# Performance work log

Measured on AMD Instinct MI355X. Metric: run time of the kernel, lower is better.

The kernel has to match this reference:

```python
"""Hybrid interleaved decoder trunk: DEPTH pre-RMSNorm residual layers whose token mixer
cycles (layer i uses mixer i mod 3) retention -> chunked causal gMLP -> forgetting attention,
each followed by a dense SwiGLU FFN. All mixers are causal.

Inputs: x (BATCH, SEQ, D_MODEL) float32, positions (BATCH, SEQ) int32, and per-mixer
parameter stacks whose leading axis counts the layers that use that mixer.
Output: (BATCH, SEQ, D_MODEL).
"""
import jax
import jax.numpy as jnp
from jax import lax

D_MODEL = 2048
BATCH = 2
SEQ = 4096
DEPTH = 4

N_MIXERS = 3
CHUNK = 128
EPS = 1e-6

RET_HEADS = 8
RET_DK = D_MODEL // RET_HEADS
RET_DV = 2 * D_MODEL // RET_HEADS
RET_IN = 2 * RET_HEADS * RET_DK + 2 * RET_HEADS * RET_DV
ROPE_BASE = 10000.0

GMLP_DFFN = 6 * D_MODEL
GMLP_HALF = GMLP_DFFN // 2
GMLP_GROUPS = 8
GMLP_GW = GMLP_HALF // GMLP_GROUPS

FOX_HEADS = 16
FOX_HD = D_MODEL // FOX_HEADS
FOX_IN = 4 * FOX_HEADS * FOX_HD + FOX_HEADS

FFN_HIDDEN = -(-8 * D_MODEL // (3 * 256)) * 256

N_RET = (DEPTH + N_MIXERS - 1) // N_MIXERS
N_GMLP = (DEPTH + N_MIXERS - 2) // N_MIXERS
N_FOX = DEPTH // N_MIXERS


def rms_norm(x, g):
    xf = x.astype(jnp.float32)
    y = xf * lax.rsqrt(jnp.mean(xf * xf, axis=-1, keepdims=True) + EPS)
    return (y * g.astype(jnp.float32)).astype(x.dtype)


def standardize(x):
    xf = x.astype(jnp.float32)
    xc = xf - jnp.mean(xf, axis=-1, keepdims=True)
    return xc * lax.rsqrt(jnp.mean(xc * xc, axis=-1, keepdims=True) + EPS)


def rotary(t, positions):
    half = t.shape[-1] // 2
    inv_freq = ROPE_BASE ** (-jnp.arange(half, dtype=jnp.float32) / half)
    ang = positions.astype(jnp.float32)[:, :, None, None] * inv_freq
    cos, sin = jnp.cos(ang), jnp.sin(ang)
    t1, t2 = t[..., :half], t[..., half:]
    return jnp.concatenate([t1 * cos - t2 * sin, t2 * cos + t1 * sin], axis=-1)


def retention_mixer(h, positions, w_in, gn_g, w_out):
    """Multi-scale retention, chunkwise-recurrent form."""
    f32 = jnp.float32
    B, S, _ = h.shape
    H, dk, dv, C = RET_HEADS, RET_DK, RET_DV, CHUNK
    nc = S // C
    proj = h @ w_in
    q, k, v, g = jnp.split(proj, [H * dk, 2 * H * dk, 2 * H * dk + H * dv], axis=-1)
    q = rotary(q.astype(f32).reshape(B, S, H, dk), positions)
    k = rotary(k.astype(f32).reshape(B, S, H, dk), positions) * (dk ** -0.5)
    v = v.astype(f32).reshape(B, S, H, dv)

    def to_chunks(t):
        return t.reshape(B, nc, C, H, t.shape[-1]).transpose(1, 0, 3, 2, 4)

    log_gamma = jnp.log1p(-jnp.exp2(-5.0 - jnp.arange(H, dtype=f32)))
    idx = jnp.arange(C, dtype=f32)
    dist = idx[:, None] - idx[None, :]
    decay_in = jnp.where(dist >= 0,
                         jnp.exp(jnp.maximum(dist, 0.0)[None] * log_gamma[:, None, None]),
                         0.0)
    q_decay = jnp.exp((idx + 1.0)[None, :] * log_gamma[:, None])[..., None]
    k_decay = jnp.exp((C - 1.0 - idx)[None, :] * log_gamma[:, None])[..., None]
    chunk_decay = jnp.exp(C * log_gamma)[:, None, None]

    def step(state, xs):
        qi, ki, vi = xs
        scores = jnp.einsum('bhnd,bhmd->bhnm', qi, ki) * decay_in
        inner = jnp.einsum('bhnm,bhme->bhne', scores, vi)
        cross = jnp.einsum('bhnd,bhde->bhne', qi, state) * q_decay
        state = state * chunk_decay + jnp.einsum('bhmd,bhme->bhde', ki * k_decay, vi)
        return state, inner + cross

    state0 = jnp.zeros((B, H, dk, dv), f32)
    _, o = lax.scan(step, state0, (to_chunks(q), to_chunks(k), to_chunks(v)))
    o = o.transpose(1, 0, 3, 2, 4).reshape(B, S, H, dv)
    o = standardize(o).reshape(B, S, H * dv) * gn_g.astype(f32)
    y = jax.nn.silu(g.astype(f32)) * o
    return y.astype(h.dtype) @ w_out


def gmlp_mixer(h, w_in, ln_g, ln_b, w_s, b_s, w_out):
    """Spatial gating u * (W_s v + b) with causal 128x128 W_s per channel group, per chunk."""
    f32 = jnp.float32
    B, S, _ = h.shape
    G, gw, C = GMLP_GROUPS, GMLP_GW, CHUNK
    nc = S // C
    z = jax.nn.gelu(h @ w_in, approximate=False)
    u, v = jnp.split(z, 2, axis=-1)
    v = (standardize(v) * ln_g.astype(f32) + ln_b.astype(f32)).astype(h.dtype)
    v = v.reshape(B, nc, C, G, gw)
    w_causal = jnp.tril(w_s)
    mixed = jnp.einsum('gts,bnsgc->bntgc', w_causal, v) + b_s.T[None, None, :, :, None]
    y = u * mixed.reshape(B, S, GMLP_HALF)
    return y @ w_out


def fox_mixer(h, w_in, b_f, qn_g, kn_g, w_out):
    """Forgetting attention: softmax(q.k/sqrt(d) + c_t - c_s), c = cumsum log sigmoid forget gate."""
    f32 = jnp.float32
    B, S, _ = h.shape
    H, hd, C = FOX_HEADS, FOX_HD, CHUNK
    D = H * hd
    nb = S // C
    proj = h @ w_in
    q, k, v, g, f_logit = jnp.split(proj, [D, 2 * D, 3 * D, 4 * D], axis=-1)
    q = rms_norm(q.reshape(B, S, H, hd), qn_g).astype(f32)
    k = rms_norm(k.reshape(B, S, H, hd), kn_g).astype(f32)
    v = v.reshape(B, S, H, hd).astype(f32)
    log_f = jax.nn.log_sigmoid(f_logit.astype(f32) + b_f.astype(f32))
    c = jnp.cumsum(log_f, axis=1)
    scale = hd ** -0.5
    q_blocks = q.reshape(B, nb, C, H, hd).transpose(1, 0, 3, 2, 4)
    c_blocks = c.reshape(B, nb, C, H).transpose(1, 0, 3, 2)
    k_all = k.transpose(0, 2, 1, 3)
    v_all = v.transpose(0, 2, 1, 3)
    c_keys = c.transpose(0, 2, 1)
    key_pos = jnp.arange(S)

    def attend_block(args):
        qi, ci, bi = args
        q_pos = bi * C + jnp.arange(C)
        logits = (jnp.einsum('bhqd,bhkd->bhqk', qi, k_all) * scale
                  + (ci[..., :, None] - c_keys[:, :, None, :]))
        logits = jnp.where(key_pos[None, :] <= q_pos[:, None], logits, -jnp.inf)
        p = jax.nn.softmax(logits, axis=-1)
        return jnp.einsum('bhqk,bhkd->bhqd', p, v_all)

    o = lax.map(attend_block, (q_blocks, c_blocks, jnp.arange(nb)))
    o = o.transpose(1, 0, 3, 2, 4).reshape(B, S, D)
    y = jax.nn.sigmoid(g.astype(f32)) * o
    return y.astype(h.dtype) @ w_out


def swiglu(h, w_gate, w_up, w_down):
    return (jax.nn.silu(h @ w_gate) * (h @ w_up)) @ w_down


def _normal(key, shape, scale):
    return jax.random.normal(key, shape, jnp.float32) * scale


def setup_inputs(seed: int = 0) -> dict:
    key = jax.random.key(seed)
    ks = jax.random.split(key, 24)
    D = D_MODEL
    out_scale = (2.0 * DEPTH) ** -0.5
    return {
        "x": _normal(ks[0], (BATCH, SEQ, D), 1.0),
        "positions": jnp.broadcast_to(jnp.arange(SEQ, dtype=jnp.int32), (BATCH, SEQ)),
        "mix_norm_g": 1.0 + _normal(ks[1], (DEPTH, D), 0.1),
        "ffn_norm_g": 1.0 + _normal(ks[2], (DEPTH, D), 0.1),
        "ret_w_in": _normal(ks[3], (N_RET, D, RET_IN), D ** -0.5),
        "ret_gn_g": 1.0 + _normal(ks[4], (N_RET, RET_HEADS * RET_DV), 0.1),
        "ret_w_out": _normal(ks[5], (N_RET, RET_HEADS * RET_DV, D), (RET_HEADS * RET_DV) ** -0.5 * out_scale),
        "gmlp_w_in": _normal(ks[6], (N_GMLP, D, GMLP_DFFN), D ** -0.5),
        "gmlp_ln_g": 1.0 + _normal(ks[7], (N_GMLP, GMLP_HALF), 0.1),
        "gmlp_ln_b": _normal(ks[8], (N_GMLP, GMLP_HALF), 0.1),
        "gmlp_w_s": _normal(ks[9], (N_GMLP, GMLP_GROUPS, CHUNK, CHUNK), 0.5 * CHUNK ** -0.5),
        "gmlp_b_s": 1.0 + _normal(ks[10], (N_GMLP, GMLP_GROUPS, CHUNK), 0.1),
        "gmlp_w_out": _normal(ks[11], (N_GMLP, GMLP_HALF, D), GMLP_HALF ** -0.5 * out_scale),
        "fox_w_in": _normal(ks[12], (N_FOX, D, FOX_IN), D ** -0.5),
        "fox_b_f": jax.random.uniform(ks[13], (N_FOX, FOX_HEADS), jnp.float32, 1.0, 5.0),
        "fox_qn_g": 1.0 + _normal(ks[14], (N_FOX, FOX_HD), 0.1),
        "fox_kn_g": 1.0 + _normal(ks[15], (N_FOX, FOX_HD), 0.1),
        "fox_w_out": _normal(ks[16], (N_FOX, D, D), D ** -0.5 * out_scale),
        "ffn_w_gate": _normal(ks[17], (DEPTH, D, FFN_HIDDEN), D ** -0.5),
        "ffn_w_up": _normal(ks[18], (DEPTH, D, FFN_HIDDEN), D ** -0.5),
        "ffn_w_down": _normal(ks[19], (DEPTH, FFN_HIDDEN, D), FFN_HIDDEN ** -0.5 * out_scale),
    }


def reference(x, positions, mix_norm_g, ffn_norm_g,
              ret_w_in, ret_gn_g, ret_w_out,
              gmlp_w_in, gmlp_ln_g, gmlp_ln_b, gmlp_w_s, gmlp_b_s, gmlp_w_out,
              fox_w_in, fox_b_f, fox_qn_g, fox_kn_g, fox_w_out,
              ffn_w_gate, ffn_w_up, ffn_w_down):
    for i in range(DEPTH):
        kind, j = i % N_MIXERS, i // N_MIXERS
        h = rms_norm(x, mix_norm_g[i])
        if kind == 0:
            y = retention_mixer(h, positions, ret_w_in[j], ret_gn_g[j], ret_w_out[j])
        elif kind == 1:
            y = gmlp_mixer(h, gmlp_w_in[j], gmlp_ln_g[j], gmlp_ln_b[j],
                           gmlp_w_s[j], gmlp_b_s[j], gmlp_w_out[j])
        else:
            y = fox_mixer(h, fox_w_in[j], fox_b_f[j], fox_qn_g[j], fox_kn_g[j], fox_w_out[j])
        x = x + y
        h = rms_norm(x, ffn_norm_g[i])
        x = x + swiglu(h, ffn_w_gate[i], ffn_w_up[i], ffn_w_down[i])
    return x
```

## Files before the change

### kernel.hip

```cpp
#include <hip/hip_runtime.h>
#include <cstdio>
#include <cstdint>
#include <cmath>
namespace pg8 {
#define PG8_LAS __attribute__((address_space(3)))
typedef unsigned short bf16_t;
typedef short bf16x8 __attribute__((ext_vector_type(8)));
typedef float f32x4 __attribute__((ext_vector_type(4)));
typedef unsigned u32x4 __attribute__((ext_vector_type(4)));
constexpr int BM = 256, BK = 64, HALF = 128, HTB = HALF * BK * 2  , STAGE_BYTES = 8 * HTB, NXCD = 8, WGM = 8;

__host__ __device__ __forceinline__ int lds_byte(int r, int c) { const int st = (r >> 4) * 2 + (c >> 5), rr = r & 15, cc = c & 31, ob = rr * 64 + cc * 2; return st * 1024 + (ob ^ (((ob >> 9) & 1) << 5)); }
__host__ __device__ __forceinline__ void stage_rc(int b, int& R, int& C) { const int st = b / 1024, sb = b % 1024, swz = sb ^ (((sb >> 9) & 1) << 5); R = (st >> 1) * 16 + swz / 64; C = (st & 1) * 32 + (swz % 64) / 2; }
__host__ __device__ __forceinline__ int perm32(int rho) { const int n = rho >> 4, i = rho & 15; return 8 * (i >> 2) + 4 * n + (i & 3); }

struct Unit { int pm, pn; };
struct Gemm { const bf16_t* A; const bf16_t* Bt; int M, N, K; };

struct StaticOrder {
    int nM, nN, nwg, G, c;
    __host__ __device__ void init(int M, int N, int G_, int c_) { nM = M / BM; nN = N / BM; nwg = nM * nN; G = G_; c = c_; }
    __host__ __device__ bool next(int i, Unit& u) const {
        const long L = (long)i * G + c; if (L >= nwg) return false;
        int wgid = (int)L; { const int q = nwg / NXCD, r = nwg % NXCD, xcd = wgid % NXCD, off = wgid / NXCD; wgid = (xcd < r ? xcd * (q + 1) : r * (q + 1) + (xcd - r) * q) + off; }
        const int nig = WGM * nN, gid = wgid / nig, fm = gid * WGM, gsz = (nM - fm) < WGM ? (nM - fm) : WGM;
        u.pm = fm + ((wgid % nig) % gsz); u.pn = (wgid % nig) / gsz; return true;
    }
    __device__ __forceinline__ void a_ready(const Unit&) const {}
    __device__ __forceinline__ void done(const Unit&) const {}
};

__device__ __forceinline__ unsigned cvt_pk_bf16(float lo, float hi) { unsigned r; asm volatile("v_cvt_pk_bf16_f32 %0, %1, %2" : "=v"(r) : "v"(lo), "v"(hi)); return r; }
typedef float f32x2 __attribute__((ext_vector_type(2)));
__device__ __forceinline__ f32x2 gelu_pk(f32x2 v) {
    const f32x2 av = __builtin_elementwise_abs(v), d = av * 0.2316418882f + 1.0f;
    f32x2 t; t.x = __builtin_amdgcn_rcpf(d.x); t.y = __builtin_amdgcn_rcpf(d.y);
    f32x2 q = t * 0.5307027145f + (-0.7265760135f); q = q * t + 0.7107068705f; q = q * t + (-0.142248368f); q = q * t + 0.127414796f; q = q * t;
    const f32x2 s = (v * v) * (-0.72134752044f);
    f32x2 e; e.x = __builtin_amdgcn_exp2f(s.x); e.y = __builtin_amdgcn_exp2f(s.y);
    const f32x2 m = v * (q * e), r = v - m;
    f32x2 o; o.x = v.x < 0.f ? m.x : r.x; o.y = v.y < 0.f ? m.y : r.y; return o;
}

typedef float f32x2v __attribute__((ext_vector_type(2)));
typedef __bf16 bf16x2v __attribute__((ext_vector_type(2)));
__device__ __forceinline__ unsigned cvtpk(float lo, float hi) { f32x2v v = {lo, hi}; bf16x2v b = __builtin_convertvector(v, bf16x2v); return __builtin_bit_cast(unsigned, b); }
__device__ __forceinline__ u32x4 pack8(const f32x4 a, const f32x4 b) { u32x4 w; w.x = cvtpk(a[0], a[1]); w.y = cvtpk(a[2], a[3]); w.z = cvtpk(b[0], b[1]); w.w = cvtpk(b[2], b[3]); return w; }
__device__ __forceinline__ float fast_sigmoid(float x) { return __builtin_amdgcn_rcpf(1.0f + __builtin_amdgcn_exp2f(-1.44269504f * x)); }

struct EpiRes {
    static constexpr bool PERM = false, AFTER_DRAIN = false;
    const float* base; float* out; int ldc;
    __device__ __forceinline__ void operator()(const f32x4 (&acc)[2][2][4][2], const Unit& u, int wr, int wc, int fr, int fq) const {
        const int row0 = u.pm * BM + wr * 64 + fr, col0 = u.pn * BM + wc * 32 + 4 * fq;
#pragma unroll
        for (int ai = 0; ai < 2; ++ai)
#pragma unroll
            for (int m = 0; m < 4; ++m) { const size_t off = (size_t)(row0 + ai * HALF + m * 16) * ldc + col0;
#pragma unroll
                for (int bj = 0; bj < 2; ++bj)
#pragma unroll
                    for (int n = 0; n < 2; ++n) { const f32x4 bs = *(const f32x4*)(base + off + bj * HALF + n * 16); *(f32x4*)(out + off + bj * HALF + n * 16) = bs + acc[ai][bj][m][n]; }
                if (m & 1) asm volatile("" ::: "memory"); }
    }
};
struct EpiSwiglu {
    static constexpr bool PERM = true, AFTER_DRAIN = false;
    bf16_t* O; int ldc;
    __device__ __forceinline__ void operator()(const f32x4 (&acc)[2][2][4][2], const Unit& u, int wr, int wc, int fr, int fq) const {
        const int row0 = u.pm * BM + wr * 64 + fr, col0 = u.pn * HALF + wc * 32 + 8 * fq;
#pragma unroll
        for (int ai = 0; ai < 2; ++ai)
#pragma unroll
            for (int m = 0; m < 4; ++m) { bf16_t* rowp = O + (size_t)(row0 + ai * HALF + m * 16) * ldc + col0;
                f32x4 v0, v1;
#pragma unroll
                for (int j = 0; j < 4; ++j) { const float g0 = acc[ai][0][m][0][j], g1 = acc[ai][0][m][1][j];
                    v0[j] = g0 * fast_sigmoid(g0) * acc[ai][1][m][0][j]; v1[j] = g1 * fast_sigmoid(g1) * acc[ai][1][m][1][j]; }
                *(u32x4*)rowp = pack8(v0, v1); }
    }
};

struct EpiSwigluProbe {
    static constexpr bool PERM = true, AFTER_DRAIN = false;
    bf16_t* O; int never;
    __device__ __forceinline__ void operator()(const f32x4 (&acc)[2][2][4][2], const Unit& u, int wr, int wc, int fr, int fq) const {
        if (never) {
#pragma unroll
        for (int ai = 0; ai < 2; ++ai)
#pragma unroll
            for (int m = 0; m < 4; ++m) { bf16_t* rowp = O + (size_t)(u.pm * BM + wr * 64 + fr + ai * HALF + m * 16) * 5632 + u.pn * HALF + wc * 32 + 8 * fq;
                *(u32x4*)rowp = pack8(acc[ai][0][m][0] + acc[ai][1][m][0], acc[ai][0][m][1] + acc[ai][1][m][1]); } }
    }
};
struct EpiRetIn {
    static constexpr bool PERM = true, AFTER_DRAIN = false;
    bf16_t *q, *k, *v, *g; const float *cs, *sn;
    __device__ __forceinline__ void operator()(const f32x4 (&acc)[2][2][4][2], const Unit& u, int wr, int wc, int fr, int fq) const {
        const int pn = u.pn, ci = wc * 32 + 8 * fq;
#pragma unroll
        for (int ai = 0; ai < 2; ++ai)
#pragma unroll
            for (int m = 0; m < 4; ++m) {
                const int row = u.pm * BM + ai * HALF + wr * 64 + m * 16 + fr, b = row >> 12, s = row & 4095;
                if (pn < 16) {
                    const int h = pn & 7; const float sc = pn < 8 ? 1.0f : 0.0625f;
                    bf16_t* dst = (pn < 8 ? q : k) + ((size_t)((b * 8 + h) * 4096 + s)) * 256 + ci;
                    f32x4 o1[2], o2[2];
#pragma unroll
                    for (int n = 0; n < 2; ++n) { const f32x4 c4 = *(const f32x4*)(cs + (size_t)row * 128 + ci + 4 * n), s4 = *(const f32x4*)(sn + (size_t)row * 128 + ci + 4 * n);
                        const f32x4 x1 = acc[ai][0][m][n], x2 = acc[ai][1][m][n];
                        o1[n] = (x1 * c4 - x2 * s4) * sc; o2[n] = (x2 * c4 + x1 * s4) * sc; }
                    *(u32x4*)dst = pack8(o1[0], o1[1]); *(u32x4*)(dst + 128) = pack8(o2[0], o2[1]);
                } else if (pn < 32) {
                    const int t = pn - 16, h = t >> 1, hf = t & 1;
                    bf16_t* dst = v + ((size_t)((b * 8 + h) * 4096 + s)) * 512 + hf * 256 + ci;
                    *(u32x4*)dst = pack8(acc[ai][0][m][0], acc[ai][0][m][1]); *(u32x4*)(dst + 128) = pack8(acc[ai][1][m][0], acc[ai][1][m][1]);
                } else {
                    bf16_t* dst = g + (size_t)row * 4096 + (pn - 32) * 256 + ci;
                    *(u32x4*)dst = pack8(acc[ai][0][m][0], acc[ai][0][m][1]); *(u32x4*)(dst + 128) = pack8(acc[ai][1][m][0], acc[ai][1][m][1]);
                }
            }
    }
};
struct EpiGeluUV {
    static constexpr bool PERM = true, AFTER_DRAIN = false;
    bf16_t *uo, *vo; f32x2v* part;
    __device__ __forceinline__ void operator()(const f32x4 (&acc)[2][2][4][2], const Unit& u, int wr, int wc, int fr, int fq) const {
        const bool isv = u.pn >= 24; const int ct = isv ? u.pn - 24 : u.pn; bf16_t* dstb = isv ? vo : uo;
#pragma unroll
        for (int ai = 0; ai < 2; ++ai)
#pragma unroll
            for (int m = 0; m < 4; ++m) {
                const int row = u.pm * BM + ai * HALF + wr * 64 + m * 16 + fr;
                bf16_t* dst = dstb + (size_t)row * 6144 + ct * 256 + wc * 32 + 8 * fq;
                float s = 0.f, ss = 0.f;
#pragma unroll
                for (int bj = 0; bj < 2; ++bj) { const f32x4 v0 = acc[ai][bj][m][0], v1 = acc[ai][bj][m][1];
                    const f32x2 a = gelu_pk((f32x2){v0[0], v0[1]}), b = gelu_pk((f32x2){v0[2], v0[3]}), c = gelu_pk((f32x2){v1[0], v1[1]}), d = gelu_pk((f32x2){v1[2], v1[3]});
                    const f32x4 z0 = {a.x, a.y, b.x, b.y}, z1 = {c.x, c.y, d.x, d.y};
                    *(u32x4*)(dst + bj * HALF) = pack8(z0, z1);
                    s += (z0[0] + z0[1]) + (z0[2] + z0[3]) + (z1[0] + z1[1]) + (z1[2] + z1[3]);
                    ss += (z0[0] * z0[0] + z0[1] * z0[1]) + (z0[2] * z0[2] + z0[3] * z0[3]) + (z1[0] * z1[0] + z1[1] * z1[1]) + (z1[2] * z1[2] + z1[3] * z1[3]); }
                if (isv) { s += __shfl_xor(s, 16); s += __shfl_xor(s, 32); ss += __shfl_xor(ss, 16); ss += __shfl_xor(ss, 32);
                    if (fq == 0) part[((size_t)row * 24 + ct) * 4 + wc] = (f32x2v){s, ss}; }
            }
    }
};
struct EpiFoxIn {
    static constexpr bool PERM = true, AFTER_DRAIN = false;
    bf16_t* O; size_t stride;
    __device__ __forceinline__ void operator()(const f32x4 (&acc)[2][2][4][2], const Unit& u, int wr, int wc, int fr, int fq) const {
        const int t = u.pn >> 3; bf16_t* base = O + (size_t)t * stride + (u.pn & 7) * 256 + wc * 32 + 8 * fq;
#pragma unroll
        for (int ai = 0; ai < 2; ++ai)
#pragma unroll
            for (int m = 0; m < 4; ++m) { bf16_t* dst = base + (size_t)(u.pm * BM + ai * HALF + wr * 64 + m * 16 + fr) * 2048;
#pragma unroll
                for (int bj = 0; bj < 2; ++bj) { f32x4 v0 = acc[ai][bj][m][0], v1 = acc[ai][bj][m][1];
                    if (t == 3) {
#pragma unroll
                        for (int j = 0; j < 4; ++j) { v0[j] = fast_sigmoid(v0[j]); v1[j] = fast_sigmoid(v1[j]); } }
                    *(u32x4*)(dst + bj * HALF) = pack8(v0, v1); } }
    }
};

template <class Epi, class Sched, bool ALIGN_EPI = false, bool SP2 = false>
__device__ __forceinline__ void gemm_phase(PG8_LAS unsigned char* lds, const Gemm g, const Sched& S, const Epi& E) {
    const int tid = threadIdx.x, wid = __builtin_amdgcn_readfirstlane(tid >> 6), lane = tid & 63, wr = wid >> 2, wc = wid & 3, fr = lane & 15, fq = lane >> 4;
    const int K = g.K, nt = K / BK;
    unsigned voffA[2], voffB[2];
#pragma unroll
    for (int i = 0; i < 2; ++i) { int R, C; stage_rc(tid * 16 + i * 8192, R, C); const int Rb = Epi::PERM ? ((R & ~31) + perm32(R & 31)) : R;
        voffA[i] = (unsigned)(R * K + C) * 2u; voffB[i] = (unsigned)(Rb * K + C) * 2u; }
    const size_t kstep = (size_t)(BK * 2);
    const size_t hstep = (size_t)HALF * K * 2;
    const size_t tstep = 2 * hstep;
    const unsigned ldsw = (unsigned)wid * 1024u;
    const int aoff = lds_byte(wr * 64 + fr, fq * 8), boff = lds_byte(wc * 32 + fr, fq * 8);
#define PG8_SA(b, h) (((b) * 2 + (h)) * HTB)
#define PG8_SB(b, h) ((4 + (b) * 2 + (h)) * HTB)
#define PG8_STAGE(bufoff, gbase, voff) do { _Pragma("unroll") for (int _i = 0; _i < 2; ++_i) \
        __builtin_amdgcn_global_load_lds((const unsigned*)((const char*)(gbase) + (voff)[_i]), (PG8_LAS unsigned*)(lds + (bufoff) + ldsw + _i * 8192), 16, 0, 0); } while (0)
#define PG8_LDA(dst, b, h) do { _Pragma("unroll") for (int m = 0; m < 4; ++m) _Pragma("unroll") for (int k = 0; k < 2; ++k) dst[m][k] = *(const PG8_LAS bf16x8*)(lds + PG8_SA(b, h) + aoff + m * 2048 + k * 1024); } while (0)
#define PG8_LDB(dst, b, h) do { _Pragma("unroll") for (int n = 0; n < 2; ++n) _Pragma("unroll") for (int k = 0; k < 2; ++k) dst[n][k] = *(const PG8_LAS bf16x8*)(lds + PG8_SB(b, h) + boff + n * 2048 + k * 1024); } while (0)
#define PG8_MMA(ai, bj, At, Bt) do { __builtin_amdgcn_s_setprio(1); _Pragma("unroll") for (int m = 0; m < 4; ++m) _Pragma("unroll") for (int n = 0; n < 2; ++n) _Pragma("unroll") for (int k = 0; k < 2; ++k) \
        acc[ai][bj][m][n] = __builtin_amdgcn_mfma_f32_16x16x32_bf16(Bt[n][k], At[m][k], acc[ai][bj][m][n], 0, 0, 0); __builtin_amdgcn_s_setprio(0); } while (0)
#define PG8_WAIT_V(n) asm volatile("s_waitcnt vmcnt(" #n ")" ::: "memory")
#define PG8_WAIT_L(n) asm volatile("s_waitcnt lgkmcnt(" #n ")" ::: "memory")
#define PG8_BAR __builtin_amdgcn_s_barrier()
#define PG8_SCHED __builtin_amdgcn_sched_barrier(0)
    Unit cur, nxt; int ui = 0;
    if (!S.next(0, cur)) return;
    f32x4 acc[2][2][4][2];
#pragma unroll
    for (int a = 0; a < 2; ++a)
#pragma unroll
        for (int b = 0; b < 2; ++b)
#pragma unroll
            for (int m = 0; m < 4; ++m)
#pragma unroll
                for (int n = 0; n < 2; ++n) acc[a][b][m][n] = (f32x4){0.f, 0.f, 0.f, 0.f};
    bf16x8 At[4][2], B0[2][2], B1[2][2];
    const char* cA = (const char*)g.A + (size_t)cur.pm * tstep; const char* cB = (const char*)g.Bt + (size_t)cur.pn * tstep;
    S.a_ready(cur);
    if constexpr (SP2) {
        PG8_STAGE(PG8_SB(0, 0), cB, voffB); PG8_STAGE(PG8_SB(0, 1), cB + hstep, voffB); PG8_STAGE(PG8_SA(0, 0), cA, voffA); PG8_STAGE(PG8_SA(0, 1), cA + hstep, voffA);
        if (wr == 1) PG8_BAR;
        PG8_WAIT_V(2); PG8_BAR;
        PG8_STAGE(PG8_SB(1, 0), cB + kstep, voffB); PG8_STAGE(PG8_SA(1, 0), cA + kstep, voffA); PG8_STAGE(PG8_SB(1, 1), cB + hstep + kstep, voffB);
        PG8_WAIT_V(6); PG8_BAR;
    } else {
        PG8_STAGE(PG8_SB(0, 0), cB, voffB); PG8_STAGE(PG8_SA(0, 0), cA, voffA); PG8_STAGE(PG8_SB(0, 1), cB + hstep, voffB); PG8_STAGE(PG8_SA(0, 1), cA + hstep, voffA);
        if (wr == 1) PG8_BAR;
        PG8_WAIT_V(4); PG8_BAR;
        PG8_STAGE(PG8_SB(1, 0), cB + kstep, voffB); PG8_STAGE(PG8_SA(1, 0), cA + kstep, voffA); PG8_STAGE(PG8_SB(1, 1), cB + hstep + kstep, voffB);
        PG8_WAIT_V(6); PG8_BAR;
    }
    for (;;) {
        const bool has_next = S.next(ui + 1, nxt);
        const char* nA = has_next ? (const char*)g.A + (size_t)nxt.pm * tstep : cA; const char* nB = has_next ? (const char*)g.Bt + (size_t)nxt.pn * tstep : cB;
        for (int t = 0; t < nt; t += 2) {
            const bool last = (t == nt - 2);
            const char* a1 = cA + (size_t)(t + 1) * kstep;
            const char* a2 = last ? nA : cA + (size_t)(t + 2) * kstep; const char* b2 = last ? nB : cB + (size_t)(t + 2) * kstep;
            const char* a3 = a2 + kstep; const char* b3 = b2 + kstep;
            if (last && has_next) S.a_ready(nxt);
            if constexpr (SP2) {
            PG8_LDB(B0, 0, 0); PG8_LDB(B1, 0, 1); PG8_SCHED; PG8_LDA(At, 0, 0); PG8_STAGE(PG8_SA(1, 1), a1 + hstep, voffA);
            PG8_WAIT_V(8); PG8_WAIT_L(0); PG8_BAR; PG8_MMA(0, 0, At, B0); PG8_MMA(0, 1, At, B1); PG8_BAR; PG8_SCHED;
            PG8_LDA(At, 0, 1); PG8_STAGE(PG8_SB(0, 0), b2, voffB); PG8_STAGE(PG8_SB(0, 1), b2 + hstep, voffB); PG8_STAGE(PG8_SA(0, 0), a2, voffA);
            PG8_WAIT_V(8); PG8_WAIT_L(0); PG8_BAR; PG8_MMA(1, 0, At, B0); PG8_MMA(1, 1, At, B1); PG8_BAR; PG8_SCHED;
            PG8_LDB(B0, 1, 0); PG8_LDB(B1, 1, 1); PG8_SCHED; PG8_LDA(At, 1, 0); PG8_STAGE(PG8_SA(0, 1), a2 + hstep, voffA);
            PG8_WAIT_V(8); PG8_WAIT_L(0); PG8_BAR; PG8_MMA(0, 0, At, B0); PG8_MMA(0, 1, At, B1); PG8_BAR; PG8_SCHED;
            PG8_LDA(At, 1, 1); PG8_STAGE(PG8_SB(1, 0), b3, voffB); PG8_STAGE(PG8_SB(1, 1), b3 + hstep, voffB); PG8_STAGE(PG8_SA(1, 0), a3, voffA);
            PG8_WAIT_V(8); PG8_WAIT_L(0); PG8_BAR; PG8_MMA(1, 0, At, B0); PG8_MMA(1, 1, At, B1); PG8_BAR; PG8_SCHED;
            } else {
            PG8_LDB(B0, 0, 0); PG8_SCHED; PG8_LDA(At, 0, 0); PG8_STAGE(PG8_SA(1, 1), a1 + hstep, voffA);
            PG8_WAIT_L(8); PG8_BAR; PG8_WAIT_L(0); PG8_MMA(0, 0, At, B0); PG8_BAR; PG8_SCHED;
            PG8_LDB(B1, 0, 1); PG8_STAGE(PG8_SB(0, 0), b2, voffB);
            PG8_BAR; PG8_WAIT_L(0); PG8_MMA(0, 1, At, B1); PG8_BAR;
            PG8_LDA(At, 0, 1); PG8_STAGE(PG8_SA(0, 0), a2, voffA);
            PG8_BAR; PG8_WAIT_L(0); PG8_MMA(1, 0, At, B0); PG8_BAR; PG8_SCHED;
            PG8_STAGE(PG8_SB(0, 1), b2 + hstep, voffB);
            PG8_WAIT_V(6); PG8_BAR; PG8_MMA(1, 1, At, B1); PG8_BAR;
            PG8_LDB(B0, 1, 0); PG8_SCHED; PG8_LDA(At, 1, 0); PG8_STAGE(PG8_SA(0, 1), a2 + hstep, voffA);
            PG8_WAIT_L(8); PG8_BAR; PG8_WAIT_L(0); PG8_MMA(0, 0, At, B0); PG8_BAR; PG8_SCHED;
            PG8_LDB(B1, 1, 1); PG8_STAGE(PG8_SB(1, 0), b3, voffB);
            PG8_BAR; PG8_WAIT_L(0); PG8_MMA(0, 1, At, B1); PG8_BAR;
            PG8_LDA(At, 1, 1); PG8_STAGE(PG8_SA(1, 0), a3, voffA);
            PG8_BAR; PG8_WAIT_L(0); PG8_MMA(1, 0, At, B0); PG8_BAR; PG8_SCHED;
            PG8_STAGE(PG8_SB(1, 1), b3 + hstep, voffB);
            PG8_WAIT_V(6); PG8_BAR; PG8_MMA(1, 1, At, B1); PG8_BAR;
            }
        }
        if constexpr (ALIGN_EPI) { if (wr == 0) PG8_BAR; }
        if constexpr (!Epi::AFTER_DRAIN) { E(acc, cur, wr, wc, fr, fq); S.done(cur); }
        if (!has_next) break;
#pragma unroll
        for (int a = 0; a < 2; ++a)
#pragma unroll
            for (int b = 0; b < 2; ++b)
#pragma unroll
                for (int m = 0; m < 4; ++m)
#pragma unroll
                    for (int n = 0; n < 2; ++n) acc[a][b][m][n] = (f32x4){0.f, 0.f, 0.f, 0.f};
        cur = nxt; cA = nA; cB = nB; ++ui;
        if constexpr (ALIGN_EPI) { if (wr == 1) PG8_BAR; }
    }
    PG8_WAIT_V(0);
    if constexpr (!ALIGN_EPI) { if (wr == 0) PG8_BAR; }
    PG8_BAR;
    if constexpr (Epi::AFTER_DRAIN) { E.fused(acc, cur, wr, wc, fr, fq, lds, wid, lane); S.done(cur); }
#undef PG8_SA
#undef PG8_SB
#undef PG8_STAGE
#undef PG8_LDA
#undef PG8_LDB
#undef PG8_MMA
#undef PG8_WAIT_V
#undef PG8_WAIT_L
#undef PG8_BAR
#undef PG8_SCHED
}
}

#ifndef PG8_SP2
#define PG8_SP2 true
#endif
#ifndef PG8_ALIGN
#define PG8_ALIGN true
#endif
constexpr int NWAVES = 8, NTHR = 512;
#ifndef MK_N_LAUNCHES
#define MK_N_LAUNCHES 1
#endif
constexpr int N_PHASES = 33;
constexpr int N_LAUNCHES = MK_N_LAUNCHES;
static_assert(N_LAUNCHES == 1 || N_LAUNCHES == N_PHASES, "MK_N_LAUNCHES is 1 or 33");

constexpr int BATCH = 2, SEQ = 4096, DM = 2048, M = BATCH * SEQ, DEPTH = 4;
constexpr int RET_N = 12288, GM_N = 12288, GM_HALF = 6144, FOX_LD = 8208, FOX_N = 8192, FFN_H = 5632, FFN_N2 = 2 * FFN_H;
constexpr float EPS = 1e-6f;
constexpr float LOG2E = 1.4426950408889634f;

constexpr size_t MiB = (size_t)1 << 20;
constexpr size_t WS_CTL = 0, CTL_ZERO_BYTES = 1 * MiB;
constexpr size_t WS_W_RET_IN = 1 * MiB, SZ_W_RET_IN = 48 * MiB;
constexpr size_t WS_W_RET_OUT = 97 * MiB, SZ_W_RET_OUT = 16 * MiB;
constexpr size_t WS_W_GM_IN = 129 * MiB, WS_W_GM_OUT = 177 * MiB, WS_W_FOX_IN = 201 * MiB, WS_W_FOX_OUT = 233 * MiB;
constexpr size_t WS_W_GU = 241 * MiB, SZ_W_GU = 44 * MiB;
constexpr size_t WS_W_DN = 417 * MiB, SZ_W_DN = 22 * MiB;
constexpr size_t WS_ROPE_C = 505 * MiB, WS_ROPE_S = 509 * MiB;
constexpr size_t WS_H = 513 * MiB;
constexpr size_t WS_A = 545 * MiB;
constexpr size_t WS_B = 737 * MiB;
constexpr size_t WS_C = 833 * MiB;
constexpr size_t WS_MISC = 897 * MiB, WS_END = 913 * MiB;
constexpr size_t MISC_PART = 0, MISC_RSTAT = 8 * MiB, MISC_LF = 9 * MiB, MISC_C2 = 10 * MiB;
constexpr int CW_BAR = 4096;

constexpr int RING_OFF = 0, RING_BYTES = 131072;
constexpr int LDSCTL_OFF = RING_BYTES, MISC_OFF = LDSCTL_OFF + 320;
constexpr int LDS_BYTES = 147456;
static_assert(MISC_OFF + 128 <= LDS_BYTES, "LDS map");

#define GAS __attribute__((address_space(1)))
#define LAS __attribute__((address_space(3)))
typedef unsigned short bf16;
typedef unsigned v4u __attribute__((ext_vector_type(4)));
typedef unsigned v2u __attribute__((ext_vector_type(2)));
typedef float f32x4 __attribute__((ext_vector_type(4)));
typedef float f32x2 __attribute__((ext_vector_type(2)));
typedef short bf16x8 __attribute__((ext_vector_type(8)));
typedef short s16x4 __attribute__((ext_vector_type(4)));
typedef GAS unsigned gu32;
typedef LAS unsigned char* ldsp;
#define RLX_AGENT __ATOMIC_RELAXED, __HIP_MEMORY_SCOPE_AGENT
#define LDS_WAIT() asm volatile("s_waitcnt lgkmcnt(0)" ::: "memory")
using pg8::cvtpk;
__device__ __forceinline__ float bflo(unsigned w) { return __uint_as_float(w << 16); }
__device__ __forceinline__ float bfhi(unsigned w) { return __uint_as_float(w & 0xffff0000u); }
#define MFMA16(a, b, c) __builtin_amdgcn_mfma_f32_16x16x32_bf16((a), (b), (c), 0, 0, 0)
__device__ __forceinline__ bf16x8 frag_row(const ldsp tile, int RS, int lane) { return *(const LAS bf16x8*)(tile + (lane & 15) * RS + (lane >> 4) * 16); }
typedef short v4i16_t __attribute__((ext_vector_type(4)));
__device__ __forceinline__ s16x4 vtr(const ldsp p) { return __builtin_bit_cast(s16x4, __builtin_amdgcn_ds_read_tr16_b64_v4i16((LAS v4i16_t*)p)); }
__device__ __forceinline__ bf16x8 frag_tr(const ldsp tile, int RS, int lane) {
    const ldsp a = tile + (8 * (lane >> 4) + ((lane & 15) >> 2)) * RS + 8 * (lane & 3);
    const s16x4 lo = vtr(a), hi = vtr(a + 4 * RS);
    return (bf16x8){lo[0], lo[1], lo[2], lo[3], hi[0], hi[1], hi[2], hi[3]};
}

#define XB_TMO      128
#define XB_XCNT(j)  (256  + 64 * (j))
#define XB_XSUB(j)  (1280 + 64 * (j))
#define XB_XGEN(j)  (2304 + 64 * (j))
#define XB_TOP      3328
#define XB_TOPGEN   3392
#define XCD_BAR_WORDS 3456
#define XB_SPIN_CAP (1u << 18)

__device__ __forceinline__ unsigned xb_ld(unsigned* p)              { return __hip_atomic_load(p, __ATOMIC_RELAXED, __HIP_MEMORY_SCOPE_AGENT); }
__device__ __forceinline__ unsigned xb_add(unsigned* p, unsigned v) { return __hip_atomic_fetch_add(p, v, __ATOMIC_RELAXED, __HIP_MEMORY_SCOPE_AGENT); }
__device__ __forceinline__ unsigned xb_xcc_id() { return (unsigned)__builtin_amdgcn_s_getreg((3 << 11) | 20) & 0xFu; }
#define XB_SPIN(cond, bar) do { unsigned _sp = 0; while (cond) { __builtin_amdgcn_s_sleep(1); \
    if ((++_sp & 255u) == 0u) { if (xb_ld(&(bar)[XB_TMO])) break; if (_sp > XB_SPIN_CAP) { atomicAdd(&(bar)[XB_TMO], 1u); break; } } } } while (0)

struct XcdBarrier {
    unsigned* bar; unsigned x;
    volatile LAS unsigned* st;
};

__device__ __forceinline__ XcdBarrier xcd_barrier_post(unsigned* bar, volatile LAS unsigned* st) {
    XcdBarrier b; b.bar = bar; b.x = xb_xcc_id(); b.st = st;
    if (threadIdx.x == 0) (void)xb_add(&bar[XB_XCNT(b.x)], 1u);
    return b;
}
__device__ __forceinline__ void xcd_barrier_complete(unsigned* bar, unsigned x, unsigned& nloc, unsigned& nx) {
    const unsigned G = gridDim.x * gridDim.y * gridDim.z;
    unsigned sum, cnt, mine, sp = 0u;
    for (;;) {
        sum = 0u; cnt = 0u; mine = 0u;
#pragma unroll
        for (unsigned j = 0; j < 16; ++j) { const unsigned c = xb_ld(&bar[XB_XCNT(j)]); sum += c; cnt += (c > 0u) ? 1u : 0u; mine = (j == x) ? c : mine; }
        if (sum == G) break;
        __builtin_amdgcn_s_sleep(1);
        if ((++sp & 255u) == 0u) { if (xb_ld(&bar[XB_TMO])) break; if (sp > XB_SPIN_CAP) { atomicAdd(&bar[XB_TMO], 1u); break; } }
    }
    nloc = mine > 0u ? mine : 1u; nx = cnt > 0u ? cnt : 1u;
}

__device__ __forceinline__ void xcd_barrier(const XcdBarrier& b) {
    asm volatile("s_waitcnt vmcnt(0)" ::: "memory");
    __syncthreads();
    if (threadIdx.x == 0) {
        unsigned* bar = b.bar;
        __builtin_amdgcn_s_waitcnt(0);
        unsigned nloc = b.st[0], nx = b.st[1];
        if (nloc == 0u) { xcd_barrier_complete(bar, b.x, nloc, nx); b.st[0] = nloc; b.st[1] = nx; }
        const unsigned old = xb_add(&bar[XB_XSUB(b.x)], 1u);
        const unsigned gen = old / nloc;
        if (old + 1u == (gen + 1u) * nloc) {
            __builtin_amdgcn_fence(__ATOMIC_RELEASE, "agent");
            asm volatile("s_waitcnt vmcnt(0)" ::: "memory");
            const unsigned og = xb_add(&bar[XB_TOP], 1u);
            const unsigned tg = og / nx;
            if (og + 1u == (tg + 1u) * nx) xb_add(&bar[XB_TOPGEN], 1u);
            else XB_SPIN(xb_ld(&bar[XB_TOPGEN]) == tg, bar);
            __builtin_amdgcn_fence(__ATOMIC_ACQUIRE, "agent");
            xb_add(&bar[XB_XGEN(b.x)], 1u);
            asm volatile("s_waitcnt vmcnt(0)" ::: "memory");
        } else {
            XB_SPIN(xb_ld(&bar[XB_XGEN(b.x)]) == gen, bar);
            __builtin_amdgcn_fence(__ATOMIC_ACQUIRE, "agent");
            asm volatile("s_waitcnt vmcnt(0)" ::: "memory");
        }
    }
    __syncthreads();
}

struct Frame {
    ldsp lds;
    volatile LAS unsigned* MISC;
    gu32* ctl;
    int tid, lane, wave;
    int vcu, G;
};
__device__ __forceinline__ float wave_sum(float v) {
#pragma unroll
    for (int o = 1; o < 64; o <<= 1) v += __shfl_xor(v, o);
    return v;
}
__device__ __forceinline__ float log_sigmoid(float z) { return fminf(z, 0.f) - log1pf(expf(-fabsf(z))); }

__device__ __forceinline__ void transpose_job(Frame& F, const float* W, int K, int ld, int ncols, bf16* WT, int ilv) {
    LAS float* scr = (LAS float*)(F.lds + RING_OFF + F.wave * 16384);
    const int gw = F.vcu * NWAVES + F.wave, NGW = F.G * NWAVES, lane = F.lane;
    const int nblk = ncols / 32, nitems = (K / 64) * nblk;
    for (int it = gw; it < nitems; it += NGW) {
        const int kb = it / nblk, nb = it % nblk, k0 = 64 * kb, n0 = 32 * nb;
        const int drow0 = ilv == 0 ? n0 : ((n0 >> 7) * 256 + (n0 & 127) + (ilv == 2 ? 128 : 0));
#pragma unroll 8
        for (int i = 0; i < 32; ++i) { const int kk = 2 * i + (lane >> 5); scr[kk * 33 + (lane & 31)] = W[(size_t)(k0 + kk) * ld + n0 + (lane & 31)]; }
        LDS_WAIT(); asm volatile("" ::: "memory");
        const int c = lane & 7;
#pragma unroll
        for (int j = 0; j < 4; ++j) { const int n = (lane >> 3) + 8 * j; const LAS float* s = scr + (8 * c) * 33 + n;
            v4u o; o.x = cvtpk(s[0 * 33], s[1 * 33]); o.y = cvtpk(s[2 * 33], s[3 * 33]); o.z = cvtpk(s[4 * 33], s[5 * 33]); o.w = cvtpk(s[6 * 33], s[7 * 33]);
            *(GAS v4u*)(WT + (size_t)(drow0 + n) * K + k0 + 8 * c) = o; }
        LDS_WAIT(); asm volatile("" ::: "memory");
    }
}
__device__ __forceinline__ void p0_prologue(Frame& F, const void* const* in, unsigned char* ws) {
    for (int j = 0; j < 2; ++j) {
        transpose_job(F, (const float*)in[4] + (size_t)j * DM * RET_N, DM, RET_N, RET_N, (bf16*)(ws + WS_W_RET_IN + j * SZ_W_RET_IN), 0);
        transpose_job(F, (const float*)in[6] + (size_t)j * 4096 * DM, 4096, DM, DM, (bf16*)(ws + WS_W_RET_OUT + j * SZ_W_RET_OUT), 0);
    }
    transpose_job(F, (const float*)in[7], DM, GM_N, GM_N, (bf16*)(ws + WS_W_GM_IN), 0);
    transpose_job(F, (const float*)in[12], GM_HALF, DM, DM, (bf16*)(ws + WS_W_GM_OUT), 0);
    transpose_job(F, (const float*)in[13], DM, FOX_LD, FOX_N, (bf16*)(ws + WS_W_FOX_IN), 0);
    transpose_job(F, (const float*)in[17], DM, DM, DM, (bf16*)(ws + WS_W_FOX_OUT), 0);
    for (int i = 0; i < DEPTH; ++i) {
        transpose_job(F, (const float*)in[18] + (size_t)i * DM * FFN_H, DM, FFN_H, FFN_H, (bf16*)(ws + WS_W_GU + i * SZ_W_GU), 1);
        transpose_job(F, (const float*)in[19] + (size_t)i * DM * FFN_H, DM, FFN_H, FFN_H, (bf16*)(ws + WS_W_GU + i * SZ_W_GU), 2);
        transpose_job(F, (const float*)in[20] + (size_t)i * FFN_H * DM, FFN_H, DM, DM, (bf16*)(ws + WS_W_DN + i * SZ_W_DN), 0);
    }
    { const int* pos = (const int*)in[1]; float* cs = (float*)(ws + WS_ROPE_C); float* sn = (float*)(ws + WS_ROPE_S);
      const int gid = F.vcu * NTHR + F.tid, i = gid & 127, step = (F.G * NTHR) >> 7;
      const double invf = exp2(-(double)i * (13.287712379549449 / 128.0));
      for (int r = gid >> 7; r < M; r += step) { const double ang = (double)pos[r] * invf; const double rr = ang - 6.283185307179586 * rint(ang * 0.15915494309189535);
          const float a = (float)rr; cs[(size_t)r * 128 + i] = cosf(a); sn[(size_t)r * 128 + i] = sinf(a); } }
}

template <bool FOX>
__device__ __forceinline__ void norm_phase(Frame& F, const float* x, const float* g, bf16* out, const float* wfox, const float* bfg, float* lf) {
    const int lane = F.lane;
    if (FOX) {
        for (int idx = F.tid; idx < DM * 4; idx += NTHR) { const int k = idx >> 2, qd = idx & 3; const f32x4 w = *(const f32x4*)(wfox + (size_t)k * FOX_LD + FOX_N + 4 * qd);
            const int slot = ((k >> 8) * 4 + (k & 3)) * 64 + ((k >> 2) & 63);
            *(LAS f32x4*)(F.lds + qd * 32768 + slot * 16) = w; }
        __syncthreads();
    }
    const int gw = F.vcu * NWAVES + F.wave, NGW = F.G * NWAVES;
    for (int m = gw; m < M; m += NGW) {
        const f32x4* xr = (const f32x4*)(x + (size_t)m * DM) + lane; const f32x4* gr = (const f32x4*)g + lane;
        f32x4 v[8]; float ss = 0.f;
#pragma unroll
        for (int j = 0; j < 8; ++j) { v[j] = xr[64 * j]; ss += (v[j].x * v[j].x + v[j].y * v[j].y) + (v[j].z * v[j].z + v[j].w * v[j].w); }
        const float rstd = 1.0f / sqrtf(wave_sum(ss) * (1.0f / DM) + EPS);
        v2u* o8 = (v2u*)(out + (size_t)m * DM) + lane;
#pragma unroll
        for (int j = 0; j < 8; ++j) { v[j] = v[j] * rstd * gr[64 * j]; v2u w; w.x = cvtpk(v[j].x, v[j].y); w.y = cvtpk(v[j].z, v[j].w); o8[64 * j] = w; }
        if (FOX) {
            f32x4 a[4];
#pragma unroll
            for (int qd = 0; qd < 4; ++qd) a[qd] = (f32x4){0.f, 0.f, 0.f, 0.f};
#pragma unroll
            for (int j = 0; j < 8; ++j)
#pragma unroll
                for (int e = 0; e < 4; ++e) { const float hv = v[j][e];
#pragma unroll
                    for (int qd = 0; qd < 4; ++qd) a[qd] += hv * *(const LAS f32x4*)(F.lds + qd * 32768 + ((j * 4 + e) * 64 + lane) * 16);
                    asm volatile("" ::: "memory"); }
            float z = 0.f;
#pragma unroll
            for (int qd = 0; qd < 4; ++qd)
#pragma unroll
                for (int i = 0; i < 4; ++i) { const float t = wave_sum(a[qd][i]); z = (lane == qd * 4 + i) ? t : z; }
            if (lane < 16) lf[(size_t)m * 16 + lane] = log_sigmoid(z + bfg[lane]);
        }
    }
}

__device__ __forceinline__ void ret_core_phase(Frame& F, const bf16* q, const bf16* k, const bf16* v, bf16* o) {
    constexpr int RSQ = 272, RSV = 80, RSS = 528;
    const ldsp LQ = F.lds, LK = F.lds + 34816, LV = F.lds + 69632, LV2 = F.lds + 79872, LST = F.lds + 90112;
    const int tid = F.tid, lane = F.lane, w = F.wave, g4 = lane >> 4, l15 = lane & 15;
    for (int unit = F.vcu; unit < 256; unit += F.G) {
        const int bh = unit >> 4, es = unit & 15, h = bh & 7, b = bh >> 3, e0 = es * 32;
        const float lg2 = log1pf(-exp2f(-5.0f - (float)h)) * LOG2E;
        const float cd = exp2f(128.0f * lg2);
        f32x4 st[2][2];
#pragma unroll
        for (int a = 0; a < 2; ++a)
#pragma unroll
            for (int t = 0; t < 2; ++t) st[a][t] = (f32x4){0.f, 0.f, 0.f, 0.f};
        __syncthreads();
        for (int i = tid; i < 16896 / 4; i += NTHR) ((LAS unsigned*)LST)[i] = 0u;
        v4u pq[4], pk[4], pv;
        const size_t rb0 = (size_t)bh * SEQ;
#define RC_LD_QK(cc, dd) do { _Pragma("unroll") for (int ps = 0; ps < 4; ++ps) { const int r_ = ps * 32 + (tid >> 4), c_ = tid & 15; \
            pq[ps] = *(const v4u*)(q + (rb0 + (cc) * 128 + r_) * 256 + (dd) * 128 + c_ * 8); pk[ps] = *(const v4u*)(k + (rb0 + (cc) * 128 + r_) * 256 + (dd) * 128 + c_ * 8); } } while (0)
#define RC_ST_QK() do { _Pragma("unroll") for (int ps = 0; ps < 4; ++ps) { const int r_ = ps * 32 + (tid >> 4), c_ = tid & 15; \
            *(LAS v4u*)(LQ + r_ * RSQ + c_ * 16) = pq[ps]; *(LAS v4u*)(LK + r_ * RSQ + c_ * 16) = pk[ps]; } } while (0)
#define RC_LD_V(cc) do { pv = *(const v4u*)(v + (rb0 + (cc) * 128 + (tid >> 2)) * 512 + e0 + (tid & 3) * 8); } while (0)
        RC_LD_V(0); RC_LD_QK(0, 0);
        for (int ci = 0; ci < 32; ++ci) {
            __syncthreads();
            { const int r = tid >> 2, c = tid & 3; const v4u vv = pv;
              *(LAS v4u*)(LV + r * RSV + c * 16) = vv;
              const float kd = exp2f((float)(127 - r) * lg2); v4u v2;
              v2.x = cvtpk(bflo(vv.x) * kd, bfhi(vv.x) * kd); v2.y = cvtpk(bflo(vv.y) * kd, bfhi(vv.y) * kd); v2.z = cvtpk(bflo(vv.z) * kd, bfhi(vv.z) * kd); v2.w = cvtpk(bflo(vv.w) * kd, bfhi(vv.w) * kd);
              *(LAS v4u*)(LV2 + r * RSV + c * 16) = v2; }
            f32x4 S[8], cr[2];
#pragma unroll
            for (int t = 0; t < 8; ++t) S[t] = (f32x4){0.f, 0.f, 0.f, 0.f};
            cr[0] = (f32x4){0.f, 0.f, 0.f, 0.f}; cr[1] = (f32x4){0.f, 0.f, 0.f, 0.f};
#pragma unroll
            for (int dh = 0; dh < 2; ++dh) {
                RC_ST_QK();
                if (dh == 0) RC_LD_QK(ci, 1);
                else if (ci + 1 < 32) { RC_LD_V(ci + 1); RC_LD_QK(ci + 1, 0); }
                __syncthreads();
#pragma unroll
                for (int ks = 0; ks < 4; ++ks) {
                    const bf16x8 a = frag_row(LQ + (16 * w) * RSQ + ks * 64, RSQ, lane);
#pragma unroll
                    for (int t = 0; t < 8; ++t) S[t] = MFMA16(a, frag_row(LK + (16 * t) * RSQ + ks * 64, RSQ, lane), S[t]);
#pragma unroll
                    for (int t = 0; t < 2; ++t) cr[t] = MFMA16(a, frag_row(LST + (16 * t) * RSS + (dh * 128 + ks * 32) * 2, RSS, lane), cr[t]);
                }
#pragma unroll
                for (int t = 0; t < 2; ++t) st[dh][t] = st[dh][t] * cd;
#pragma unroll
                for (int ks = 0; ks < 4; ++ks) {
                    const bf16x8 a = frag_tr(LK + (32 * ks) * RSQ + (16 * w) * 2, RSQ, lane);
#pragma unroll
                    for (int t = 0; t < 2; ++t) st[dh][t] = MFMA16(a, frag_tr(LV2 + (32 * ks) * RSV + (16 * t) * 2, RSV, lane), st[dh][t]);
                }
                __syncthreads();
#pragma unroll
                for (int t = 0; t < 2; ++t) { v2u pk2; pk2.x = cvtpk(st[dh][t][0], st[dh][t][1]); pk2.y = cvtpk(st[dh][t][2], st[dh][t][3]);
                    *(LAS v2u*)(LST + (16 * t + l15) * RSS + (dh * 128 + 16 * w + 4 * g4) * 2) = pk2; }
            }
#pragma unroll
            for (int t = 0; t < 8; ++t)
#pragma unroll
                for (int r = 0; r < 4; ++r) { const int n = 16 * w + 4 * g4 + r, mm = 16 * t + l15;
                    const float p = n >= mm ? S[t][r] * exp2f((float)(n - mm) * lg2) : 0.f;
                    *(LAS unsigned short*)(LQ + n * RSQ + mm * 2) = (unsigned short)(cvtpk(p, 0.f) & 0xffffu); }
            f32x4 in[2]; in[0] = (f32x4){0.f, 0.f, 0.f, 0.f}; in[1] = (f32x4){0.f, 0.f, 0.f, 0.f};
#pragma unroll
            for (int ks = 0; ks < 4; ++ks) {
                const bf16x8 a = frag_row(LQ + (16 * w) * RSQ + ks * 64, RSQ, lane);
#pragma unroll
                for (int t = 0; t < 2; ++t) in[t] = MFMA16(a, frag_tr(LV + (32 * ks) * RSV + (16 * t) * 2, RSV, lane), in[t]);
            }
#pragma unroll
            for (int r = 0; r < 4; ++r) { const int n = 16 * w + 4 * g4 + r; const float qd = exp2f((float)(n + 1) * lg2);
                bf16* orow = o + ((size_t)b * SEQ + ci * 128 + n) * 4096 + h * 512 + e0 + l15;
#pragma unroll
                for (int t = 0; t < 2; ++t) orow[16 * t] = (bf16)(cvtpk(in[t][r] + cr[t][r] * qd, 0.f) & 0xffffu); }
        }
    }
}

#undef RC_LD_QK
#undef RC_ST_QK
#undef RC_LD_V
__device__ __forceinline__ void ret_gn_phase(Frame& F, const bf16* o, const bf16* g, const float* gn, bf16* y) {
    const int lane = F.lane, gw = F.vcu * NWAVES + F.wave, NGW = F.G * NWAVES;
    for (int it = gw; it < M * 8; it += NGW) {
        const int row = it >> 3, h = it & 7; const size_t off = (size_t)row * 4096 + h * 512 + lane * 8;
        const v4u ov = *(const v4u*)(o + off), gv = *(const v4u*)(g + off);
        float x[8] = {bflo(ov.x), bfhi(ov.x), bflo(ov.y), bfhi(ov.y), bflo(ov.z), bfhi(ov.z), bflo(ov.w), bfhi(ov.w)};
        float gg[8] = {bflo(gv.x), bfhi(gv.x), bflo(gv.y), bfhi(gv.y), bflo(gv.z), bfhi(gv.z), bflo(gv.w), bfhi(gv.w)};
        float s = 0.f;
#pragma unroll
        for (int e = 0; e < 8; ++e) s += x[e];
        const float mean = wave_sum(s) * (1.0f / 512.0f); float qv = 0.f;
#pragma unroll
        for (int e = 0; e < 8; ++e) { x[e] -= mean; qv += x[e] * x[e]; }
        const float rstd = 1.0f / sqrtf(wave_sum(qv) * (1.0f / 512.0f) + EPS);
        const f32x4 g0 = *(const f32x4*)(gn + h * 512 + lane * 8), g1 = *(const f32x4*)(gn + h * 512 + lane * 8 + 4);
        float r[8];
#pragma unroll
        for (int e = 0; e < 8; ++e) { const float gw_ = e < 4 ? g0[e & 3] : g1[e & 3]; r[e] = x[e] * rstd * gw_ * (gg[e] * pg8::fast_sigmoid(gg[e])); }
        v4u w; w.x = cvtpk(r[0], r[1]); w.y = cvtpk(r[2], r[3]); w.z = cvtpk(r[4], r[5]); w.w = cvtpk(r[6], r[7]);
        *(v4u*)(y + off) = w;
    }
}

__device__ __forceinline__ void gm_stat_phase(Frame& F, const f32x2* part, f32x2* rstat) {
    const int lane = F.lane, gw = F.vcu * NWAVES + F.wave, NGW = F.G * NWAVES;
    for (int row = gw; row < M; row += NGW) {
        float s = 0.f, ss = 0.f;
        if (lane < 48) { const f32x4 p = *(const f32x4*)(part + (size_t)row * 96 + lane * 2); s = p.x + p.z; ss = p.y + p.w; }
        s = wave_sum(s); ss = wave_sum(ss);
        const float mean = s * (1.0f / GM_HALF), var = fmaxf(ss * (1.0f / GM_HALF) - mean * mean, 0.f);
        if (lane == 0) rstat[row] = (f32x2){mean, 1.0f / sqrtf(var + EPS)};
    }
}
__device__ __forceinline__ void gm_spatial_phase(Frame& F, const bf16* u, const bf16* v, const f32x2* rstat, const float* lng, const float* lnb, const float* wsp, const float* bsp, bf16* y) {
    constexpr int RSW = 272, RSN = 528;
    const ldsp LW = F.lds, LN = F.lds + 34816;
    const int tid = F.tid, lane = F.lane, w = F.wave, g4 = lane >> 4, l15 = lane & 15;
    for (int unit = F.vcu; unit < 1536; unit += F.G) {
        const int cs = unit % 3, gg = (unit / 3) & 7, ch = unit / 24, row0 = ch * 128, col0 = gg * 768 + cs * 256;
        __syncthreads();
#pragma unroll
        for (int ps = 0; ps < 8; ++ps) { const int id = ps * NTHR + tid, t = id >> 5, s4 = (id & 31) * 4;
            f32x4 wv = *(const f32x4*)(wsp + ((size_t)gg * 128 + t) * 128 + s4);
#pragma unroll
            for (int e = 0; e < 4; ++e) if (s4 + e > t) wv[e] = 0.f;
            v2u pk; pk.x = cvtpk(wv[0], wv[1]); pk.y = cvtpk(wv[2], wv[3]);
            *(LAS v2u*)(LW + t * RSW + s4 * 2) = pk; }
#pragma unroll
        for (int ps = 0; ps < 8; ++ps) { const int id = ps * NTHR + tid, r = id >> 5, c8 = (id & 31) * 8;
            const v4u vv = *(const v4u*)(v + (size_t)(row0 + r) * GM_HALF + col0 + c8); const f32x2 rs = rstat[row0 + r];
            const f32x4 ga = *(const f32x4*)(lng + col0 + c8), gb = *(const f32x4*)(lng + col0 + c8 + 4), ba = *(const f32x4*)(lnb + col0 + c8), bb = *(const f32x4*)(lnb + col0 + c8 + 4);
            v4u o;
            o.x = cvtpk((bflo(vv.x) - rs.x) * rs.y * ga[0] + ba[0], (bfhi(vv.x) - rs.x) * rs.y * ga[1] + ba[1]);
            o.y = cvtpk((bflo(vv.y) - rs.x) * rs.y * ga[2] + ba[2], (bfhi(vv.y) - rs.x) * rs.y * ga[3] + ba[3]);
            o.z = cvtpk((bflo(vv.z) - rs.x) * rs.y * gb[0] + bb[0], (bfhi(vv.z) - rs.x) * rs.y * gb[1] + bb[1]);
            o.w = cvtpk((bflo(vv.w) - rs.x) * rs.y * gb[2] + bb[2], (bfhi(vv.w) - rs.x) * rs.y * gb[3] + bb[3]);
            *(LAS v4u*)(LN + r * RSN + c8 * 2) = o; }
        __syncthreads();
        f32x4 acc[16];
#pragma unroll
        for (int c = 0; c < 16; ++c) acc[c] = (f32x4){0.f, 0.f, 0.f, 0.f};
#pragma unroll
        for (int ks = 0; ks < 4; ++ks) {
            const bf16x8 a = frag_row(LW + (16 * w) * RSW + ks * 64, RSW, lane);
#pragma unroll
            for (int c = 0; c < 16; ++c) acc[c] = MFMA16(a, frag_tr(LN + (32 * ks) * RSN + (16 * c) * 2, RSN, lane), acc[c]);
        }
        __syncthreads();
#pragma unroll
        for (int r = 0; r < 4; ++r) { const int t = 16 * w + 4 * g4 + r; const float bs = bsp[gg * 128 + t];
#pragma unroll
            for (int c = 0; c < 16; ++c) *(LAS unsigned short*)(LN + t * RSN + (16 * c + l15) * 2) = (unsigned short)(cvtpk(acc[c][r] + bs, 0.f) & 0xffffu); }
        __syncthreads();
#pragma unroll
        for (int ps = 0; ps < 8; ++ps) { const int id = ps * NTHR + tid, r = id >> 5, c8 = (id & 31) * 8;
            const v4u mv = *(const LAS v4u*)(LN + r * RSN + c8 * 2); const size_t off = (size_t)(row0 + r) * GM_HALF + col0 + c8; const v4u uv = *(const v4u*)(u + off);
            v4u o; o.x = cvtpk(bflo(uv.x) * bflo(mv.x), bfhi(uv.x) * bfhi(mv.x)); o.y = cvtpk(bflo(uv.y) * bflo(mv.y), bfhi(uv.y) * bfhi(mv.y));
            o.z = cvtpk(bflo(uv.z) * bflo(mv.z), bfhi(uv.z) * bfhi(mv.z)); o.w = cvtpk(bflo(uv.w) * bflo(mv.w), bfhi(uv.w) * bfhi(mv.w));
            *(v4u*)(y + off) = o; }
    }
}

__device__ __forceinline__ void fox_prep_phase(Frame& F, const bf16* qk  , bf16* qkn, const float* qg, const float* kg, const float* lf, float* c2) {
    const int lane = F.lane, gw = F.vcu * NWAVES + F.wave, NGW = F.G * NWAVES;
    for (int it = gw; it < 2 * M; it += NGW) {
        const int isk = it >= M; const size_t base = (size_t)it * DM; const float* gp = isk ? kg : qg; const float sc = isk ? 1.0f : 0.08838834764831845f * LOG2E;
#pragma unroll
        for (int j = 0; j < 4; ++j) { const int e0 = 8 * (lane + 64 * j); const v4u xv = *(const v4u*)(qk + base + e0);
            float x[8] = {bflo(xv.x), bfhi(xv.x), bflo(xv.y), bfhi(xv.y), bflo(xv.z), bfhi(xv.z), bflo(xv.w), bfhi(xv.w)};
            float ss = 0.f;
#pragma unroll
            for (int e = 0; e < 8; ++e) ss += x[e] * x[e];
            ss += __shfl_xor(ss, 1); ss += __shfl_xor(ss, 2); ss += __shfl_xor(ss, 4); ss += __shfl_xor(ss, 8);
            const float rstd = sc / sqrtf(ss * (1.0f / 128.0f) + EPS);
            const f32x4 g0 = *(const f32x4*)(gp + (e0 & 127)), g1 = *(const f32x4*)(gp + (e0 & 127) + 4);
            v4u w; w.x = cvtpk(x[0] * rstd * g0[0], x[1] * rstd * g0[1]); w.y = cvtpk(x[2] * rstd * g0[2], x[3] * rstd * g0[3]);
            w.z = cvtpk(x[4] * rstd * g1[0], x[5] * rstd * g1[1]); w.w = cvtpk(x[6] * rstd * g1[2], x[7] * rstd * g1[3]);
            *(v4u*)(qkn + base + e0) = w; }
    }
    for (int bh = F.vcu; bh < 32; bh += F.G) {
        const int b = bh >> 4, h = bh & 15, tid = F.tid; LAS float* red = (LAS float*)F.lds;
        float x[8]; float run = 0.f;
#pragma unroll
        for (int e = 0; e < 8; ++e) { run += lf[((size_t)b * SEQ + tid * 8 + e) * 16 + h]; x[e] = run; }
        float inc = run;
#pragma unroll
        for (int o = 1; o < 64; o <<= 1) { const float t = __shfl_up(inc, o); if (lane >= o) inc += t; }
        __syncthreads();
        if (lane == 63) red[F.wave] = inc;
        __syncthreads();
        float pre = inc - run;
#pragma unroll
        for (int wv = 0; wv < 8; ++wv) if (wv < F.wave) pre += red[wv];
#pragma unroll
        for (int e = 0; e < 8; ++e) c2[(size_t)bh * SEQ + tid * 8 + e] = (pre + x[e]) * LOG2E;
    }
}

__device__ __forceinline__ void fox_attn_phase(Frame& F, const bf16* qn, const bf16* kn, const bf16* vv, const bf16* gs, const float* c2, bf16* y) {
    constexpr int RSK = 272, RSP = 144;
    const ldsp LK = F.lds, LV = F.lds + 17408, LPw = F.lds + 34816 + F.wave * 2304;
    const int tid = F.tid, lane = F.lane, w = F.wave, g4 = lane >> 4, l15 = lane & 15;
    for (int pr = F.vcu; pr < 512; pr += F.G) {
        const int bh = pr >> 4, pi = pr & 15, b = bh >> 4, h = bh & 15;
        for (int half = 0; half < 2; ++half) {
            const int qb = half ? 31 - pi : pi, q0 = qb * 128, ntile = 2 * qb + 2;
            const size_t tok0 = (size_t)b * SEQ;
            bf16x8 qf[4];
#pragma unroll
            for (int ks = 0; ks < 4; ++ks) qf[ks] = *(const bf16x8*)(qn + (tok0 + q0 + 16 * w + l15) * DM + h * 128 + ks * 32 + 8 * g4);
            float cq[4], mx[4], ls[4];
#pragma unroll
            for (int r = 0; r < 4; ++r) { cq[r] = c2[(size_t)bh * SEQ + q0 + 16 * w + 4 * g4 + r]; mx[r] = -1e30f; ls[r] = 0.f; }
            f32x4 O[8];
#pragma unroll
            for (int c = 0; c < 8; ++c) O[c] = (f32x4){0.f, 0.f, 0.f, 0.f};
            v4u kr[2], vr[2];
#pragma unroll
            for (int pp = 0; pp < 2; ++pp) { const int id = tid + NTHR * pp, r = id >> 4, c = id & 15;
                kr[pp] = *(const v4u*)(kn + (tok0 + r) * DM + h * 128 + c * 8); vr[pp] = *(const v4u*)(vv + (tok0 + r) * DM + h * 128 + c * 8); }
            for (int t = 0; t < ntile; ++t) {
                __syncthreads();
#pragma unroll
                for (int pp = 0; pp < 2; ++pp) { const int id = tid + NTHR * pp, r = id >> 4, c = id & 15;
                    *(LAS v4u*)(LK + r * RSK + c * 16) = kr[pp]; *(LAS v4u*)(LV + r * RSK + c * 16) = vr[pp]; }
                __syncthreads();
                if (t + 1 < ntile) {
#pragma unroll
                    for (int pp = 0; pp < 2; ++pp) { const int id = tid + NTHR * pp, r = id >> 4, c = id & 15;
                        kr[pp] = *(const v4u*)(kn + (tok0 + 64 * (t + 1) + r) * DM + h * 128 + c * 8); vr[pp] = *(const v4u*)(vv + (tok0 + 64 * (t + 1) + r) * DM + h * 128 + c * 8); }
                }
                const int key0 = 64 * t;
                if (key0 <= q0 + 16 * w + 15) {
                    f32x4 S[4];
#pragma unroll
                    for (int tt = 0; tt < 4; ++tt) S[tt] = (f32x4){0.f, 0.f, 0.f, 0.f};
#pragma unroll
                    for (int ks = 0; ks < 4; ++ks)
#pragma unroll
                        for (int tt = 0; tt < 4; ++tt) S[tt] = MFMA16(qf[ks], frag_row(LK + (16 * tt) * RSK + ks * 64, RSK, lane), S[tt]);
                    float ck[4];
#pragma unroll
                    for (int tt = 0; tt < 4; ++tt) ck[tt] = c2[(size_t)bh * SEQ + key0 + 16 * tt + l15];
                    const bool diag = key0 + 63 > q0 + 16 * w;
                    float rm[4];
#pragma unroll
                    for (int r = 0; r < 4; ++r) { const int qrow = q0 + 16 * w + 4 * g4 + r; float mloc = -INFINITY;
#pragma unroll
                        for (int tt = 0; tt < 4; ++tt) { float s = S[tt][r] + (cq[r] - ck[tt]); if (diag && key0 + 16 * tt + l15 > qrow) s = -INFINITY; S[tt][r] = s; mloc = fmaxf(mloc, s); }
                        mloc = fmaxf(mloc, __shfl_xor(mloc, 1)); mloc = fmaxf(mloc, __shfl_xor(mloc, 2)); mloc = fmaxf(mloc, __shfl_xor(mloc, 4)); mloc = fmaxf(mloc, __shfl_xor(mloc, 8));
                        rm[r] = mloc; }
#pragma unroll
                    for (int r = 0; r < 4; ++r) { const float mnew = fmaxf(mx[r], rm[r]); const float alpha = __builtin_amdgcn_exp2f(mx[r] - mnew); mx[r] = mnew; float rs = 0.f;
#pragma unroll
                        for (int tt = 0; tt < 4; ++tt) { const float p = __builtin_amdgcn_exp2f(S[tt][r] - mnew); rs += p;
                            *(LAS unsigned short*)(LPw + (4 * g4 + r) * RSP + (16 * tt + l15) * 2) = (unsigned short)(cvtpk(p, 0.f) & 0xffffu); }
                        rs += __shfl_xor(rs, 1); rs += __shfl_xor(rs, 2); rs += __shfl_xor(rs, 4); rs += __shfl_xor(rs, 8);
                        ls[r] = ls[r] * alpha + rs;
#pragma unroll
                        for (int c = 0; c < 8; ++c) O[c][r] *= alpha; }
#pragma unroll
                    for (int k2 = 0; k2 < 2; ++k2) { const bf16x8 a = frag_row(LPw + k2 * 64, RSP, lane);
#pragma unroll
                        for (int c = 0; c < 8; ++c) O[c] = MFMA16(a, frag_tr(LV + (32 * k2) * RSK + (16 * c) * 2, RSK, lane), O[c]); }
                }
            }
#pragma unroll
            for (int r = 0; r < 4; ++r) { const float il = 1.0f / ls[r]; const size_t off = (tok0 + q0 + 16 * w + 4 * g4 + r) * DM + h * 128 + l15;
#pragma unroll
                for (int c = 0; c < 8; ++c) { const float gv = bflo((unsigned)gs[off + 16 * c]); y[off + 16 * c] = (bf16)(cvtpk(O[c][r] * il * gv, 0.f) & 0xffffu); } }
        }
    }
}
#ifndef R_RET_CORE
#define R_RET_CORE 1
#endif
#ifndef R_RET_GN
#define R_RET_GN 1
#endif
#ifndef R_GM_SP
#define R_GM_SP 1
#endif
#ifndef R_FOX_ATTN
#define R_FOX_ATTN 1
#endif
#ifndef R_FOX_PREP
#define R_FOX_PREP 1
#endif
#ifndef R_PRO
#define R_PRO 1
#endif
#ifndef R_NORM
#define R_NORM 1
#endif
#ifndef R_G_SWI
#define R_G_SWI 1
#endif
#ifndef R_G_RETIN
#define R_G_RETIN 1
#endif
#ifndef X_G_RETIN
#define X_G_RETIN
#endif
#ifndef X_G_GELU
#define X_G_GELU
#endif
#ifndef X_G_FOX
#define X_G_FOX
#endif
#ifndef X_G_SWI
#define X_G_SWI
#endif
#ifndef X_G_RES1
#define X_G_RES1
#endif
#ifndef X_G_RES2
#define X_G_RES2
#endif
#ifndef X_NORMF
#define X_NORMF
#endif
#ifndef X_NORM
#define X_NORM
#endif
#ifndef X_RET_CORE
#define X_RET_CORE
#endif
#ifndef X_GM_STAT
#define X_GM_STAT
#endif
#ifndef X_FOX_PREP
#define X_FOX_PREP
#endif
#ifndef X_RET_GN
#define X_RET_GN
#endif
#ifndef X_GM_SP
#define X_GM_SP
#endif
#ifndef X_FOX_ATTN
#define X_FOX_ATTN
#endif
#ifndef X_PRO
#define X_PRO
#endif

struct Args { const void* in[21]; float* out; unsigned char* ws; int ph_lo, ph_hi, li, pad; };

#define IN(k) (lo <= (k) && (k) < hi)
#define SEAM(k) do { if (N_LAUNCHES == 1 && IN(k) && IN((k) + 1)) xcd_barrier(bar); } while (0)
template <int L>
__device__ __forceinline__ void layer_body(Frame& F, const Args& args, const XcdBarrier& bar, const int lo, const int hi) {
    unsigned char* ws = args.ws;
    const float* x_in = (const float*)args.in[0];
    float* xo = args.out;
    bf16* Hb = (bf16*)(ws + WS_H);
    bf16* A0 = (bf16*)(ws + WS_A); bf16* B0 = (bf16*)(ws + WS_B); bf16* C0 = (bf16*)(ws + WS_C);
    unsigned char* misc = ws + WS_MISC;

        constexpr int kind = L % 3, j = L / 3, pb = 1 + 8 * L;
        const float* xsrc = (L == 0) ? x_in : xo;
        if (IN(pb + 0)) {
            const float* g = (const float*)args.in[2] + (size_t)L * DM;
            if (kind == 2) { X_NORMF norm_phase<true>(F, xsrc, g, Hb, (const float*)args.in[13], (const float*)args.in[14], (float*)(misc + MISC_LF)); }
            else { for (int rep_ = 0; rep_ < R_NORM; ++rep_) norm_phase<false>(F, xsrc, g, Hb, nullptr, nullptr, nullptr); }
        }
        SEAM(pb + 0);
        if (IN(pb + 1)) {
            if (kind == 0) {
                pg8::Gemm g{Hb, (const bf16*)(ws + WS_W_RET_IN + j * SZ_W_RET_IN), M, RET_N, DM}; pg8::StaticOrder S; S.init(M, RET_N, F.G, (int)blockIdx.x);
                pg8::EpiRetIn E{A0, A0 + (size_t)M * 2048, A0 + (size_t)M * 4096, A0 + (size_t)M * 8192, (const float*)(ws + WS_ROPE_C), (const float*)(ws + WS_ROPE_S)};
                pg8::gemm_phase<pg8::EpiRetIn, pg8::StaticOrder, PG8_ALIGN, PG8_SP2>(F.lds + RING_OFF, g, S, E);
            } else if (kind == 1) {
                pg8::Gemm g{Hb, (const bf16*)(ws + WS_W_GM_IN), M, GM_N, DM}; pg8::StaticOrder S; S.init(M, GM_N, F.G, (int)blockIdx.x);
                pg8::EpiGeluUV E{A0, A0 + (size_t)M * GM_HALF, (pg8::f32x2v*)(misc + MISC_PART)};
                X_G_GELU pg8::gemm_phase<pg8::EpiGeluUV, pg8::StaticOrder, PG8_ALIGN, PG8_SP2>(F.lds + RING_OFF, g, S, E);
            } else {
                pg8::Gemm g{Hb, (const bf16*)(ws + WS_W_FOX_IN), M, FOX_N, DM}; pg8::StaticOrder S; S.init(M, FOX_N, F.G, (int)blockIdx.x);
                pg8::EpiFoxIn E{A0, (size_t)M * 2048};
                X_G_FOX pg8::gemm_phase<pg8::EpiFoxIn, pg8::StaticOrder, PG8_ALIGN, PG8_SP2>(F.lds + RING_OFF, g, S, E);
            }
        }
        SEAM(pb + 1);
        if (IN(pb + 2)) {
            if (kind == 0) { for (int rep_ = 0; rep_ < R_RET_CORE; ++rep_) ret_core_phase(F, A0, A0 + (size_t)M * 2048, A0 + (size_t)M * 4096, B0); }
            else if (kind == 1) { X_GM_STAT gm_stat_phase(F, (const f32x2*)(misc + MISC_PART), (f32x2*)(misc + MISC_RSTAT)); }
            else { for (int rep_ = 0; rep_ < R_FOX_PREP; ++rep_) fox_prep_phase(F, A0, A0 + (size_t)M * 8192, (const float*)args.in[15], (const float*)args.in[16], (const float*)(misc + MISC_LF), (float*)(misc + MISC_C2)); }
        }
        SEAM(pb + 2);
        if (IN(pb + 3)) {
            if (kind == 0) { for (int rep_ = 0; rep_ < R_RET_GN; ++rep_) ret_gn_phase(F, B0, A0 + (size_t)M * 8192, (const float*)args.in[5] + (size_t)j * 4096, C0); }
            else if (kind == 1) { for (int rep_ = 0; rep_ < R_GM_SP; ++rep_) gm_spatial_phase(F, A0, A0 + (size_t)M * GM_HALF, (const f32x2*)(misc + MISC_RSTAT), (const float*)args.in[8], (const float*)args.in[9], (const float*)args.in[10], (const float*)args.in[11], B0); }
            else { for (int rep_ = 0; rep_ < R_FOX_ATTN; ++rep_) fox_attn_phase(F, A0 + (size_t)M * 8192, A0 + (size_t)M * 10240, A0 + (size_t)M * 4096, A0 + (size_t)M * 6144, (const float*)(misc + MISC_C2), B0); }
        }
        SEAM(pb + 3);
        if (IN(pb + 4)) {
            const bf16* Ain = kind == 0 ? C0 : B0; const int K = kind == 0 ? 4096 : (kind == 1 ? GM_HALF : DM);
            const bf16* Wt = kind == 0 ? (const bf16*)(ws + WS_W_RET_OUT + j * SZ_W_RET_OUT) : (kind == 1 ? (const bf16*)(ws + WS_W_GM_OUT) : (const bf16*)(ws + WS_W_FOX_OUT));
            pg8::Gemm g{Ain, Wt, M, DM, K}; pg8::StaticOrder S; S.init(M, DM, F.G, (int)blockIdx.x);
            pg8::EpiRes E{xsrc, xo, DM};
            X_G_RES1 pg8::gemm_phase<pg8::EpiRes, pg8::StaticOrder, PG8_ALIGN, PG8_SP2>(F.lds + RING_OFF, g, S, E);
        }
        SEAM(pb + 4);
        if (IN(pb + 5)) for (int rep_ = 0; rep_ < R_NORM; ++rep_) norm_phase<false>(F, xo, (const float*)args.in[3] + (size_t)L * DM, Hb, nullptr, nullptr, nullptr);
        SEAM(pb + 5);
        if (IN(pb + 6)) {
            pg8::Gemm g{Hb, (const bf16*)(ws + WS_W_GU + L * SZ_W_GU), M, FFN_N2, DM}; pg8::StaticOrder S; S.init(M, FFN_N2, F.G, (int)blockIdx.x);
            pg8::EpiSwiglu E{A0, FFN_H};
            pg8::gemm_phase<pg8::EpiSwiglu, pg8::StaticOrder, PG8_ALIGN, PG8_SP2>(F.lds + RING_OFF, g, S, E);
            if (R_G_SWI == 2) { __syncthreads(); pg8::gemm_phase<pg8::EpiSwiglu, pg8::StaticOrder, PG8_ALIGN, PG8_SP2>(F.lds + RING_OFF, g, S, E); }
            if (R_G_SWI == 3) { __syncthreads(); pg8::EpiSwigluProbe E2{A0, args.ph_lo < 0 ? 1 : 0}; pg8::gemm_phase<pg8::EpiSwigluProbe, pg8::StaticOrder, PG8_ALIGN, PG8_SP2>(F.lds + RING_OFF, g, S, E2); }
        }
        SEAM(pb + 6);
        if (IN(pb + 7)) {
            pg8::Gemm g{A0, (const bf16*)(ws + WS_W_DN + L * SZ_W_DN), M, DM, FFN_H}; pg8::StaticOrder S; S.init(M, DM, F.G, (int)blockIdx.x);
            pg8::EpiRes E{xo, xo, DM};
            X_G_RES2 pg8::gemm_phase<pg8::EpiRes, pg8::StaticOrder, PG8_ALIGN, PG8_SP2>(F.lds + RING_OFF, g, S, E);
        }
        SEAM(pb + 7);
    }
#undef IN
#undef SEAM
__global__ void __launch_bounds__(NWAVES * 64, 2) trunk_fwd(Args args) {
    extern __shared__ __attribute__((aligned(16))) unsigned char lds[];
    Frame F;
    F.lds = (ldsp)lds;
    F.MISC = (volatile LAS unsigned*)(F.lds + MISC_OFF);
    F.tid = threadIdx.x; F.lane = F.tid & 63; F.wave = __builtin_amdgcn_readfirstlane(F.tid >> 6);
    F.G = gridDim.x; { const int bx = blockIdx.x; F.vcu = (F.G % 8 == 0) ? (bx % 8) * (F.G / 8) + bx / 8 : bx; }
    unsigned char* ws = args.ws;
    F.ctl = (gu32*)(ws + WS_CTL);
    for (int u = F.tid; u < (LDS_BYTES - LDSCTL_OFF) / 4; u += NWAVES * 64) ((LAS unsigned*)(F.lds + LDSCTL_OFF))[u] = 0u;
    __syncthreads();
    XcdBarrier bar; bar.bar = (unsigned*)(F.ctl + CW_BAR); bar.x = 0; bar.st = nullptr;
    if (N_LAUNCHES == 1) bar = xcd_barrier_post((unsigned*)(F.ctl + CW_BAR), F.MISC + 8);
    const int lo = args.ph_lo, hi = args.ph_hi;
#define IN(k) (lo <= (k) && (k) < hi)
#define SEAM(k) do { if (N_LAUNCHES == 1 && IN(k) && IN((k) + 1)) xcd_barrier(bar); } while (0)

    const float* x_in = (const float*)args.in[0];
    float* xo = args.out;
    bf16* Hb = (bf16*)(ws + WS_H);
    bf16* A0 = (bf16*)(ws + WS_A); bf16* B0 = (bf16*)(ws + WS_B); bf16* C0 = (bf16*)(ws + WS_C);
    unsigned char* misc = ws + WS_MISC;

    if (IN(0)) for (int rep_ = 0; rep_ < R_PRO; ++rep_) p0_prologue(F, args.in, ws);
    SEAM(0);

    layer_body<0>(F, args, bar, lo, hi); layer_body<1>(F, args, bar, lo, hi); layer_body<2>(F, args, bar, lo, hi); layer_body<3>(F, args, bar, lo, hi);
#undef IN
#undef SEAM
}

extern "C" void kernel_launch(void* const* d_in, const int* in_sizes, int n_in, void* d_out, int out_size, void* d_ws, size_t ws_size, hipStream_t stream) {
    static int grid = 0;
    if (grid == 0) {
        if (n_in != 21 || in_sizes[0] != M * DM || out_size != M * DM || ws_size < WS_END) { fprintf(stderr, "kernel_launch: unexpected shapes (n_in %d, in0 %d, out %d, ws %zu); nothing launched\n", n_in, n_in > 0 ? in_sizes[0] : -1, out_size, ws_size); grid = -1; return; }
        int dev = 0, cus = 0, per_cu = 0;
        if (hipGetDevice(&dev) != hipSuccess || hipDeviceGetAttribute(&cus, hipDeviceAttributeMultiprocessorCount, dev) != hipSuccess) { grid = -1; return; }
        if (hipFuncSetAttribute((const void*)trunk_fwd, hipFuncAttributeMaxDynamicSharedMemorySize, LDS_BYTES) != hipSuccess) { fprintf(stderr, "kernel_launch: hipFuncSetAttribute failed\n"); grid = -1; return; }
        if (hipOccupancyMaxActiveBlocksPerMultiprocessor(&per_cu, (const void*)trunk_fwd, NWAVES * 64, LDS_BYTES) != hipSuccess || per_cu < 1)
            fprintf(stderr, "kernel_launch: note: occupancy query reports %d workgroups per CU\n", per_cu);
        (void)hipGetLastError();
        grid = cus;
    }
    if (grid < 0) return;
    if (hipMemsetAsync((char*)d_ws + WS_CTL, 0, CTL_ZERO_BYTES, stream) != hipSuccess) return;
    Args a{};
    for (int i = 0; i < 21; ++i) a.in[i] = d_in[i];
    a.out = (float*)d_out; a.ws = (unsigned char*)d_ws;
    for (int li = 0; li < N_LAUNCHES; ++li) {
        a.ph_lo = (N_LAUNCHES == 1) ? 0 : li; a.ph_hi = (N_LAUNCHES == 1) ? N_PHASES : li + 1; a.li = li; a.pad = 0;
        hipLaunchKernelGGL(trunk_fwd, dim3(grid), dim3(NWAVES * 64), LDS_BYTES, stream, a);
        const hipError_t le = hipPeekAtLastError();
        if (le != hipSuccess) { fprintf(stderr, "kernel_launch: launch %d failed: %s\n", li, hipGetErrorName(le)); break; }
    }
}
```

Baseline: 5.416 ms.

## Fold RMSNorm gains into weights and row scales into GEMM epilogues, removing norm phases

The RMSNorm gain vectors are now folded into the transposed bf16 weights during the prologue. The per-row inverse RMS is applied as a scale inside the input-GEMM epilogues, taken from an LDS table filled by a new RsOrder scheduler. The residual epilogues write a bf16 copy of x and atomically add row sums of squares, so the separate norm phases and their grid barriers go away, cutting the phase count from 33 to 25. The cost is extra epilogue work, global float atomics, and scaling that is applied after bf16 rounding rather than before.

```diff
diff --git a/kernel.hip b/kernel.hip
--- a/kernel.hip
+++ b/kernel.hip
@@ -49,35 +49,52 @@
 __device__ __forceinline__ float fast_sigmoid(float x) { return __builtin_amdgcn_rcpf(1.0f + __builtin_amdgcn_exp2f(-1.44269504f * x)); }
 
 struct EpiRes {
-    static constexpr bool PERM = false, AFTER_DRAIN = false;
-    const float* base; float* out; int ldc;
+    static constexpr bool PERM = true, AFTER_DRAIN = false;
+    const float* base; float* out; bf16_t* xb; float* rs; int ldc;
     __device__ __forceinline__ void operator()(const f32x4 (&acc)[2][2][4][2], const Unit& u, int wr, int wc, int fr, int fq) const {
-        const int row0 = u.pm * BM + wr * 64 + fr, col0 = u.pn * BM + wc * 32 + 4 * fq;
+        const int row0 = u.pm * BM + wr * 64 + fr, col0 = u.pn * BM + wc * 32 + 8 * fq;
 #pragma unroll
         for (int ai = 0; ai < 2; ++ai)
 #pragma unroll
-            for (int m = 0; m < 4; ++m) { const size_t off = (size_t)(row0 + ai * HALF + m * 16) * ldc + col0;
-#pragma unroll
-                for (int bj = 0; bj < 2; ++bj)
-#pragma unroll
-                    for (int n = 0; n < 2; ++n) { const f32x4 bs = *(const f32x4*)(base + off + bj * HALF + n * 16); *(f32x4*)(out + off + bj * HALF + n * 16) = bs + acc[ai][bj][m][n]; }
+            for (int m = 0; m < 4; ++m) { const int row = row0 + ai * HALF + m * 16; const size_t off = (size_t)row * ldc + col0; float ss = 0.f;
+#pragma unroll
+                for (int bj = 0; bj < 2; ++bj) { const f32x4 b0 = *(const f32x4*)(base + off + bj * HALF), b1 = *(const f32x4*)(base + off + bj * HALF + 4);
+                    const f32x4 x0 = b0 + acc[ai][bj][m][0], x1 = b1 + acc[ai][bj][m][1];
+                    *(f32x4*)(out + off + bj * HALF) = x0; *(f32x4*)(out + off + bj * HALF + 4) = x1;
+                    *(u32x4*)(xb + off + bj * HALF) = pack8(x0, x1);
+                    ss += (x0[0] * x0[0] + x0[1] * x0[1]) + (x0[2] * x0[2] + x0[3] * x0[3]) + (x1[0] * x1[0] + x1[1] * x1[1]) + (x1[2] * x1[2] + x1[3] * x1[3]); }
+                ss += __shfl_xor(ss, 16); ss += __shfl_xor(ss, 32);
+                if (rs != nullptr && fq == 0) __hip_atomic_fetch_add(rs + row, ss, __ATOMIC_RELAXED, __HIP_MEMORY_SCOPE_AGENT);
                 if (m & 1) asm volatile("" ::: "memory"); }
+    }
+};
+__device__ __forceinline__ float row_rstd(const float* rs, int row) { return 1.0f / sqrtf(rs[row] * (1.0f / 2048.0f) + 1e-6f); }
+struct RsOrder : StaticOrder {
+    const float* rs; PG8_LAS float* tab; mutable float pend; mutable int nready;
+    __device__ __forceinline__ void a_ready(const Unit& u) const {
+        if (threadIdx.x < 256) { pend = rs[u.pm * BM + threadIdx.x];
+            if (nready == 0) tab[threadIdx.x] = 1.0f / sqrtf(pend * (1.0f / 2048.0f) + 1e-6f); }
+        ++nready;
+    }
+    __device__ __forceinline__ void done(const Unit&) const {
+        if (threadIdx.x < 256) tab[((nready - 1) & 1) * 256 + threadIdx.x] = 1.0f / sqrtf(pend * (1.0f / 2048.0f) + 1e-6f);
     }
 };
 struct EpiSwiglu {
     static constexpr bool PERM = true, AFTER_DRAIN = false;
-    bf16_t* O; int ldc;
+    bf16_t* O; int ldc; const PG8_LAS float* tab; mutable int ui;
     __device__ __forceinline__ void operator()(const f32x4 (&acc)[2][2][4][2], const Unit& u, int wr, int wc, int fr, int fq) const {
         const int row0 = u.pm * BM + wr * 64 + fr, col0 = u.pn * HALF + wc * 32 + 8 * fq;
 #pragma unroll
         for (int ai = 0; ai < 2; ++ai)
 #pragma unroll
-            for (int m = 0; m < 4; ++m) { bf16_t* rowp = O + (size_t)(row0 + ai * HALF + m * 16) * ldc + col0;
+            for (int m = 0; m < 4; ++m) { bf16_t* rowp = O + (size_t)(row0 + ai * HALF + m * 16) * ldc + col0; const float r = tab[(ui & 1) * 256 + wr * 64 + fr + ai * HALF + m * 16];
                 f32x4 v0, v1;
 #pragma unroll
-                for (int j = 0; j < 4; ++j) { const float g0 = acc[ai][0][m][0][j], g1 = acc[ai][0][m][1][j];
-                    v0[j] = g0 * fast_sigmoid(g0) * acc[ai][1][m][0][j]; v1[j] = g1 * fast_sigmoid(g1) * acc[ai][1][m][1][j]; }
+                for (int j = 0; j < 4; ++j) { const float g0 = acc[ai][0][m][0][j] * r, g1 = acc[ai][0][m][1][j] * r;
+                    v0[j] = g0 * fast_sigmoid(g0) * (acc[ai][1][m][0][j] * r); v1[j] = g1 * fast_sigmoid(g1) * (acc[ai][1][m][1][j] * r); }
                 *(u32x4*)rowp = pack8(v0, v1); }
+        ++ui;
     }
 };
 
@@ -95,16 +112,16 @@
 };
 struct EpiRetIn {
     static constexpr bool PERM = true, AFTER_DRAIN = false;
-    bf16_t *q, *k, *v, *g; const float *cs, *sn;
+    bf16_t *q, *k, *v, *g; const float *cs, *sn; const PG8_LAS float* tab; mutable int ui;
     __device__ __forceinline__ void operator()(const f32x4 (&acc)[2][2][4][2], const Unit& u, int wr, int wc, int fr, int fq) const {
         const int pn = u.pn, ci = wc * 32 + 8 * fq;
 #pragma unroll
         for (int ai = 0; ai < 2; ++ai)
 #pragma unroll
             for (int m = 0; m < 4; ++m) {
-                const int row = u.pm * BM + ai * HALF + wr * 64 + m * 16 + fr, b = row >> 12, s = row & 4095;
+                const int row = u.pm * BM + ai * HALF + wr * 64 + m * 16 + fr, b = row >> 12, s = row & 4095; const float rr = tab[(ui & 1) * 256 + ai * HALF + wr * 64 + m * 16 + fr];
                 if (pn < 16) {
-                    const int h = pn & 7; const float sc = pn < 8 ? 1.0f : 0.0625f;
+                    const int h = pn & 7; const float sc = (pn < 8 ? 1.0f : 0.0625f) * rr;
                     bf16_t* dst = (pn < 8 ? q : k) + ((size_t)((b * 8 + h) * 4096 + s)) * 256 + ci;
                     f32x4 o1[2], o2[2];
 #pragma unroll
@@ -115,17 +132,18 @@
                 } else if (pn < 32) {
                     const int t = pn - 16, h = t >> 1, hf = t & 1;
                     bf16_t* dst = v + ((size_t)((b * 8 + h) * 4096 + s)) * 512 + hf * 256 + ci;
-                    *(u32x4*)dst = pack8(acc[ai][0][m][0], acc[ai][0][m][1]); *(u32x4*)(dst + 128) = pack8(acc[ai][1][m][0], acc[ai][1][m][1]);
+                    *(u32x4*)dst = pack8(acc[ai][0][m][0] * rr, acc[ai][0][m][1] * rr); *(u32x4*)(dst + 128) = pack8(acc[ai][1][m][0] * rr, acc[ai][1][m][1] * rr);
                 } else {
                     bf16_t* dst = g + (size_t)row * 4096 + (pn - 32) * 256 + ci;
-                    *(u32x4*)dst = pack8(acc[ai][0][m][0], acc[ai][0][m][1]); *(u32x4*)(dst + 128) = pack8(acc[ai][1][m][0], acc[ai][1][m][1]);
+                    *(u32x4*)dst = pack8(acc[ai][0][m][0] * rr, acc[ai][0][m][1] * rr); *(u32x4*)(dst + 128) = pack8(acc[ai][1][m][0] * rr, acc[ai][1][m][1] * rr);
                 }
             }
+        ++ui;
     }
 };
 struct EpiGeluUV {
     static constexpr bool PERM = true, AFTER_DRAIN = false;
-    bf16_t *uo, *vo; f32x2v* part;
+    bf16_t *uo, *vo; f32x2v* part; const PG8_LAS float* tab; mutable int ui;
     __device__ __forceinline__ void operator()(const f32x4 (&acc)[2][2][4][2], const Unit& u, int wr, int wc, int fr, int fq) const {
         const bool isv = u.pn >= 24; const int ct = isv ? u.pn - 24 : u.pn; bf16_t* dstb = isv ? vo : uo;
 #pragma unroll
@@ -134,9 +152,9 @@
             for (int m = 0; m < 4; ++m) {
                 const int row = u.pm * BM + ai * HALF + wr * 64 + m * 16 + fr;
                 bf16_t* dst = dstb + (size_t)row * 6144 + ct * 256 + wc * 32 + 8 * fq;
-                float s = 0.f, ss = 0.f;
-#pragma unroll
-                for (int bj = 0; bj < 2; ++bj) { const f32x4 v0 = acc[ai][bj][m][0], v1 = acc[ai][bj][m][1];
+                float s = 0.f, ss = 0.f; const float rr = tab[(ui & 1) * 256 + ai * HALF + wr * 64 + m * 16 + fr];
+#pragma unroll
+                for (int bj = 0; bj < 2; ++bj) { const f32x4 v0 = acc[ai][bj][m][0] * rr, v1 = acc[ai][bj][m][1] * rr;
                     const f32x2 a = gelu_pk((f32x2){v0[0], v0[1]}), b = gelu_pk((f32x2){v0[2], v0[3]}), c = gelu_pk((f32x2){v1[0], v1[1]}), d = gelu_pk((f32x2){v1[2], v1[3]});
                     const f32x4 z0 = {a.x, a.y, b.x, b.y}, z1 = {c.x, c.y, d.x, d.y};
                     *(u32x4*)(dst + bj * HALF) = pack8(z0, z1);
@@ -145,23 +163,25 @@
                 if (isv) { s += __shfl_xor(s, 16); s += __shfl_xor(s, 32); ss += __shfl_xor(ss, 16); ss += __shfl_xor(ss, 32);
                     if (fq == 0) part[((size_t)row * 24 + ct) * 4 + wc] = (f32x2v){s, ss}; }
             }
+        ++ui;
     }
 };
 struct EpiFoxIn {
     static constexpr bool PERM = true, AFTER_DRAIN = false;
-    bf16_t* O; size_t stride;
+    bf16_t* O; size_t stride; const PG8_LAS float* tab; mutable int ui;
     __device__ __forceinline__ void operator()(const f32x4 (&acc)[2][2][4][2], const Unit& u, int wr, int wc, int fr, int fq) const {
         const int t = u.pn >> 3; bf16_t* base = O + (size_t)t * stride + (u.pn & 7) * 256 + wc * 32 + 8 * fq;
 #pragma unroll
         for (int ai = 0; ai < 2; ++ai)
 #pragma unroll
-            for (int m = 0; m < 4; ++m) { bf16_t* dst = base + (size_t)(u.pm * BM + ai * HALF + wr * 64 + m * 16 + fr) * 2048;
-#pragma unroll
-                for (int bj = 0; bj < 2; ++bj) { f32x4 v0 = acc[ai][bj][m][0], v1 = acc[ai][bj][m][1];
+            for (int m = 0; m < 4; ++m) { const int row = u.pm * BM + ai * HALF + wr * 64 + m * 16 + fr; bf16_t* dst = base + (size_t)row * 2048; const float rr = tab[(ui & 1) * 256 + ai * HALF + wr * 64 + m * 16 + fr];
+#pragma unroll
+                for (int bj = 0; bj < 2; ++bj) { f32x4 v0 = acc[ai][bj][m][0] * rr, v1 = acc[ai][bj][m][1] * rr;
                     if (t == 3) {
 #pragma unroll
                         for (int j = 0; j < 4; ++j) { v0[j] = fast_sigmoid(v0[j]); v1[j] = fast_sigmoid(v1[j]); } }
                     *(u32x4*)(dst + bj * HALF) = pack8(v0, v1); } }
+        ++ui;
     }
 };
 
@@ -295,9 +315,9 @@
 #ifndef MK_N_LAUNCHES
 #define MK_N_LAUNCHES 1
 #endif
-constexpr int N_PHASES = 33;
+constexpr int N_PHASES = 25;
 constexpr int N_LAUNCHES = MK_N_LAUNCHES;
-static_assert(N_LAUNCHES == 1 || N_LAUNCHES == N_PHASES, "MK_N_LAUNCHES is 1 or 33");
+static_assert(N_LAUNCHES == 1 || N_LAUNCHES == N_PHASES, "MK_N_LAUNCHES is 1 or 25");
 
 constexpr int BATCH = 2, SEQ = 4096, DM = 2048, M = BATCH * SEQ, DEPTH = 4;
 constexpr int RET_N = 12288, GM_N = 12288, GM_HALF = 6144, FOX_LD = 8208, FOX_N = 8192, FFN_H = 5632, FFN_N2 = 2 * FFN_H;
@@ -317,11 +337,12 @@
 constexpr size_t WS_B = 737 * MiB;
 constexpr size_t WS_C = 833 * MiB;
 constexpr size_t WS_MISC = 897 * MiB, WS_END = 913 * MiB;
-constexpr size_t MISC_PART = 0, MISC_RSTAT = 8 * MiB, MISC_LF = 9 * MiB, MISC_C2 = 10 * MiB;
+constexpr size_t MISC_PART = 0, MISC_RSTAT = 8 * MiB, MISC_LF = 9 * MiB, MISC_RSS = 11 * MiB;
 constexpr int CW_BAR = 4096;
 
 constexpr int RING_OFF = 0, RING_BYTES = 131072;
 constexpr int LDSCTL_OFF = RING_BYTES, MISC_OFF = LDSCTL_OFF + 320;
+constexpr int RSTAB_OFF = LDSCTL_OFF + 1024;
 constexpr int LDS_BYTES = 147456;
 static_assert(MISC_OFF + 128 <= LDS_BYTES, "LDS map");
 
@@ -433,7 +454,7 @@
 }
 __device__ __forceinline__ float log_sigmoid(float z) { return fminf(z, 0.f) - log1pf(expf(-fabsf(z))); }
 
-__device__ __forceinline__ void transpose_job(Frame& F, const float* W, int K, int ld, int ncols, bf16* WT, int ilv) {
+__device__ __forceinline__ void transpose_job(Frame& F, const float* W, int K, int ld, int ncols, bf16* WT, int ilv, const float* gvec) {
     LAS float* scr = (LAS float*)(F.lds + RING_OFF + F.wave * 16384);
     const int gw = F.vcu * NWAVES + F.wave, NGW = F.G * NWAVES, lane = F.lane;
     const int nblk = ncols / 32, nitems = (K / 64) * nblk;
@@ -444,72 +465,42 @@
         for (int i = 0; i < 32; ++i) { const int kk = 2 * i + (lane >> 5); scr[kk * 33 + (lane & 31)] = W[(size_t)(k0 + kk) * ld + n0 + (lane & 31)]; }
         LDS_WAIT(); asm volatile("" ::: "memory");
         const int c = lane & 7;
+        f32x4 ga = {1.f, 1.f, 1.f, 1.f}, gb = {1.f, 1.f, 1.f, 1.f};
+        if (gvec) { ga = *(const f32x4*)(gvec + k0 + 8 * c); gb = *(const f32x4*)(gvec + k0 + 8 * c + 4); }
 #pragma unroll
         for (int j = 0; j < 4; ++j) { const int n = (lane >> 3) + 8 * j; const LAS float* s = scr + (8 * c) * 33 + n;
-            v4u o; o.x = cvtpk(s[0 * 33], s[1 * 33]); o.y = cvtpk(s[2 * 33], s[3 * 33]); o.z = cvtpk(s[4 * 33], s[5 * 33]); o.w = cvtpk(s[6 * 33], s[7 * 33]);
+            v4u o; o.x = cvtpk(s[0 * 33] * ga[0], s[1 * 33] * ga[1]); o.y = cvtpk(s[2 * 33] * ga[2], s[3 * 33] * ga[3]); o.z = cvtpk(s[4 * 33] * gb[0], s[5 * 33] * gb[1]); o.w = cvtpk(s[6 * 33] * gb[2], s[7 * 33] * gb[3]);
             *(GAS v4u*)(WT + (size_t)(drow0 + n) * K + k0 + 8 * c) = o; }
         LDS_WAIT(); asm volatile("" ::: "memory");
     }
 }
 __device__ __forceinline__ void p0_prologue(Frame& F, const void* const* in, unsigned char* ws) {
+    const float* mixg = (const float*)in[2]; const float* ffng = (const float*)in[3];
     for (int j = 0; j < 2; ++j) {
-        transpose_job(F, (const float*)in[4] + (size_t)j * DM * RET_N, DM, RET_N, RET_N, (bf16*)(ws + WS_W_RET_IN + j * SZ_W_RET_IN), 0);
-        transpose_job(F, (const float*)in[6] + (size_t)j * 4096 * DM, 4096, DM, DM, (bf16*)(ws + WS_W_RET_OUT + j * SZ_W_RET_OUT), 0);
-    }
-    transpose_job(F, (const float*)in[7], DM, GM_N, GM_N, (bf16*)(ws + WS_W_GM_IN), 0);
-    transpose_job(F, (const float*)in[12], GM_HALF, DM, DM, (bf16*)(ws + WS_W_GM_OUT), 0);
-    transpose_job(F, (const float*)in[13], DM, FOX_LD, FOX_N, (bf16*)(ws + WS_W_FOX_IN), 0);
-    transpose_job(F, (const float*)in[17], DM, DM, DM, (bf16*)(ws + WS_W_FOX_OUT), 0);
+        transpose_job(F, (const float*)in[4] + (size_t)j * DM * RET_N, DM, RET_N, RET_N, (bf16*)(ws + WS_W_RET_IN + j * SZ_W_RET_IN), 0, mixg + (size_t)(3 * j) * DM);
+        transpose_job(F, (const float*)in[6] + (size_t)j * 4096 * DM, 4096, DM, DM, (bf16*)(ws + WS_W_RET_OUT + j * SZ_W_RET_OUT), 0, nullptr);
+    }
+    transpose_job(F, (const float*)in[7], DM, GM_N, GM_N, (bf16*)(ws + WS_W_GM_IN), 0, mixg + DM);
+    transpose_job(F, (const float*)in[12], GM_HALF, DM, DM, (bf16*)(ws + WS_W_GM_OUT), 0, nullptr);
+    transpose_job(F, (const float*)in[13], DM, FOX_LD, FOX_N, (bf16*)(ws + WS_W_FOX_IN), 0, mixg + 2 * DM);
+    transpose_job(F, (const float*)in[17], DM, DM, DM, (bf16*)(ws + WS_W_FOX_OUT), 0, nullptr);
     for (int i = 0; i < DEPTH; ++i) {
-        transpose_job(F, (const float*)in[18] + (size_t)i * DM * FFN_H, DM, FFN_H, FFN_H, (bf16*)(ws + WS_W_GU + i * SZ_W_GU), 1);
-        transpose_job(F, (const float*)in[19] + (size_t)i * DM * FFN_H, DM, FFN_H, FFN_H, (bf16*)(ws + WS_W_GU + i * SZ_W_GU), 2);
-        transpose_job(F, (const float*)in[20] + (size_t)i * FFN_H * DM, FFN_H, DM, DM, (bf16*)(ws + WS_W_DN + i * SZ_W_DN), 0);
-    }
+        transpose_job(F, (const float*)in[18] + (size_t)i * DM * FFN_H, DM, FFN_H, FFN_H, (bf16*)(ws + WS_W_GU + i * SZ_W_GU), 1, ffng + (size_t)i * DM);
+        transpose_job(F, (const float*)in[19] + (size_t)i * DM * FFN_H, DM, FFN_H, FFN_H, (bf16*)(ws + WS_W_GU + i * SZ_W_GU), 2, ffng + (size_t)i * DM);
+        transpose_job(F, (const float*)in[20] + (size_t)i * FFN_H * DM, FFN_H, DM, DM, (bf16*)(ws + WS_W_DN + i * SZ_W_DN), 0, nullptr);
+    }
+    { const float* x = (const float*)in[0]; bf16* xb = (bf16*)(ws + WS_H); float* rss = (float*)(ws + WS_MISC + MISC_RSS);
+      const int gw = F.vcu * NWAVES + F.wave, NGW = F.G * NWAVES, lane = F.lane;
+      for (int m = gw; m < M; m += NGW) { const f32x4* xr = (const f32x4*)(x + (size_t)m * DM) + lane; v2u* o8 = (v2u*)(xb + (size_t)m * DM) + lane; float ss = 0.f;
+#pragma unroll
+          for (int j = 0; j < 8; ++j) { const f32x4 v = xr[64 * j]; ss += (v.x * v.x + v.y * v.y) + (v.z * v.z + v.w * v.w); v2u w; w.x = cvtpk(v.x, v.y); w.y = cvtpk(v.z, v.w); o8[64 * j] = w; }
+          ss = wave_sum(ss); if (lane == 0) rss[m] = ss; }
+      for (int i = F.vcu * NTHR + F.tid; i < 7 * M; i += F.G * NTHR) rss[M + i] = 0.f; }
     { const int* pos = (const int*)in[1]; float* cs = (float*)(ws + WS_ROPE_C); float* sn = (float*)(ws + WS_ROPE_S);
       const int gid = F.vcu * NTHR + F.tid, i = gid & 127, step = (F.G * NTHR) >> 7;
       const double invf = exp2(-(double)i * (13.287712379549449 / 128.0));
       for (int r = gid >> 7; r < M; r += step) { const double ang = (double)pos[r] * invf; const double rr = ang - 6.283185307179586 * rint(ang * 0.15915494309189535);
           const float a = (float)rr; cs[(size_t)r * 128 + i] = cosf(a); sn[(size_t)r * 128 + i] = sinf(a); } }
-}
-
-template <bool FOX>
-__device__ __forceinline__ void norm_phase(Frame& F, const float* x, const float* g, bf16* out, const float* wfox, const float* bfg, float* lf) {
-    const int lane = F.lane;
-    if (FOX) {
-        for (int idx = F.tid; idx < DM * 4; idx += NTHR) { const int k = idx >> 2, qd = idx & 3; const f32x4 w = *(const f32x4*)(wfox + (size_t)k * FOX_LD + FOX_N + 4 * qd);
-            const int slot = ((k >> 8) * 4 + (k & 3)) * 64 + ((k >> 2) & 63);
-            *(LAS f32x4*)(F.lds + qd * 32768 + slot * 16) = w; }
-        __syncthreads();
-    }
-    const int gw = F.vcu * NWAVES + F.wave, NGW = F.G * NWAVES;
-    for (int m = gw; m < M; m += NGW) {
-        const f32x4* xr = (const f32x4*)(x + (size_t)m * DM) + lane; const f32x4* gr = (const f32x4*)g + lane;
-        f32x4 v[8]; float ss = 0.f;
-#pragma unroll
-        for (int j = 0; j < 8; ++j) { v[j] = xr[64 * j]; ss += (v[j].x * v[j].x + v[j].y * v[j].y) + (v[j].z * v[j].z + v[j].w * v[j].w); }
-        const float rstd = 1.0f / sqrtf(wave_sum(ss) * (1.0f / DM) + EPS);
-        v2u* o8 = (v2u*)(out + (size_t)m * DM) + lane;
-#pragma unroll
-        for (int j = 0; j < 8; ++j) { v[j] = v[j] * rstd * gr[64 * j]; v2u w; w.x = cvtpk(v[j].x, v[j].y); w.y = cvtpk(v[j].z, v[j].w); o8[64 * j] = w; }
-        if (FOX) {
-            f32x4 a[4];
-#pragma unroll
-            for (int qd = 0; qd < 4; ++qd) a[qd] = (f32x4){0.f, 0.f, 0.f, 0.f};
-#pragma unroll
-            for (int j = 0; j < 8; ++j)
-#pragma unroll
-                for (int e = 0; e < 4; ++e) { const float hv = v[j][e];
-#pragma unroll
-                    for (int qd = 0; qd < 4; ++qd) a[qd] += hv * *(const LAS f32x4*)(F.lds + qd * 32768 + ((j * 4 + e) * 64 + lane) * 16);
-                    asm volatile("" ::: "memory"); }
-            float z = 0.f;
-#pragma unroll
-            for (int qd = 0; qd < 4; ++qd)
-#pragma unroll
-                for (int i = 0; i < 4; ++i) { const float t = wave_sum(a[qd][i]); z = (lane == qd * 4 + i) ? t : z; }
-            if (lane < 16) lf[(size_t)m * 16 + lane] = log_sigmoid(z + bfg[lane]);
-        }
-    }
 }
 
 __device__ __forceinline__ void ret_core_phase(Frame& F, const bf16* q, const bf16* k, const bf16* v, bf16* o) {
@@ -680,116 +671,157 @@
     }
 }
 
-__device__ __forceinline__ void fox_prep_phase(Frame& F, const bf16* qk  , bf16* qkn, const float* qg, const float* kg, const float* lf, float* c2) {
+__device__ __forceinline__ void fox_prep_phase(Frame& F, const bf16* qk  , bf16* qkn, const float* qg, const float* kg,
+                                               const float* x, const float* rs, const float* gmix, const float* wfox, const float* bfg, float* lf) {
     const int lane = F.lane, gw = F.vcu * NWAVES + F.wave, NGW = F.G * NWAVES;
+    for (int idx = F.tid; idx < DM * 4; idx += NTHR) { const int k = idx >> 2, qd = idx & 3; const f32x4 w = *(const f32x4*)(wfox + (size_t)k * FOX_LD + FOX_N + 4 * qd) * gmix[k];
+        const int slot = ((k >> 8) * 4 + (k & 3)) * 64 + ((k >> 2) & 63);
+        *(LAS f32x4*)(F.lds + qd * 32768 + slot * 16) = w; }
+    __syncthreads();
+    for (int m = gw; m < M; m += NGW) {
+        const f32x4* xr = (const f32x4*)(x + (size_t)m * DM) + lane;
+        f32x4 v[8];
+#pragma unroll
+        for (int j = 0; j < 8; ++j) v[j] = xr[64 * j];
+        f32x4 a[4];
+#pragma unroll
+        for (int qd = 0; qd < 4; ++qd) a[qd] = (f32x4){0.f, 0.f, 0.f, 0.f};
+#pragma unroll
+        for (int j = 0; j < 8; ++j)
+#pragma unroll
+            for (int e = 0; e < 4; ++e) { const float hv = v[j][e];
+#pragma unroll
+                for (int qd = 0; qd < 4; ++qd) a[qd] += hv * *(const LAS f32x4*)(F.lds + qd * 32768 + ((j * 4 + e) * 64 + lane) * 16);
+                asm volatile("" ::: "memory"); }
+        float z = 0.f;
+#pragma unroll
+        for (int qd = 0; qd < 4; ++qd)
+#pragma unroll
+            for (int i = 0; i < 4; ++i) { const float t = wave_sum(a[qd][i]); z = (lane == qd * 4 + i) ? t : z; }
+        if (lane < 16) lf[(size_t)m * 16 + lane] = log_sigmoid(z * pg8::row_rstd(rs, m) + bfg[lane]);
+    }
     for (int it = gw; it < 2 * M; it += NGW) {
         const int isk = it >= M; const size_t base = (size_t)it * DM; const float* gp = isk ? kg : qg; const float sc = isk ? 1.0f : 0.08838834764831845f * LOG2E;
 #pragma unroll
         for (int j = 0; j < 4; ++j) { const int e0 = 8 * (lane + 64 * j); const v4u xv = *(const v4u*)(qk + base + e0);
-            float x[8] = {bflo(xv.x), bfhi(xv.x), bflo(xv.y), bfhi(xv.y), bflo(xv.z), bfhi(xv.z), bflo(xv.w), bfhi(xv.w)};
+            float x8[8] = {bflo(xv.x), bfhi(xv.x), bflo(xv.y), bfhi(xv.y), bflo(xv.z), bfhi(xv.z), bflo(xv.w), bfhi(xv.w)};
             float ss = 0.f;
 #pragma unroll
-            for (int e = 0; e < 8; ++e) ss += x[e] * x[e];
+            for (int e = 0; e < 8; ++e) ss += x8[e] * x8[e];
             ss += __shfl_xor(ss, 1); ss += __shfl_xor(ss, 2); ss += __shfl_xor(ss, 4); ss += __shfl_xor(ss, 8);
             const float rstd = sc / sqrtf(ss * (1.0f / 128.0f) + EPS);
             const f32x4 g0 = *(const f32x4*)(gp + (e0 & 127)), g1 = *(const f32x4*)(gp + (e0 & 127) + 4);
-            v4u w; w.x = cvtpk(x[0] * rstd * g0[0], x[1] * rstd * g0[1]); w.y = cvtpk(x[2] * rstd * g0[2], x[3] * rstd * g0[3]);
-            w.z = cvtpk(x[4] * rstd * g1[0], x[5] * rstd * g1[1]); w.w = cvtpk(x[6] * rstd * g1[2], x[7] * rstd * g1[3]);
+            v4u w; w.x = cvtpk(x8[0] * rstd * g0[0], x8[1] * rstd * g0[1]); w.y = cvtpk(x8[2] * rstd * g0[2], x8[3] * rstd * g0[3]);
+            w.z = cvtpk(x8[4] * rstd * g1[0], x8[5] * rstd * g1[1]); w.w = cvtpk(x8[6] * rstd * g1[2], x8[7] * rstd * g1[3]);
             *(v4u*)(qkn + base + e0) = w; }
     }
-    for (int bh = F.vcu; bh < 32; bh += F.G) {
-        const int b = bh >> 4, h = bh & 15, tid = F.tid; LAS float* red = (LAS float*)F.lds;
-        float x[8]; float run = 0.f;
-#pragma unroll
-        for (int e = 0; e < 8; ++e) { run += lf[((size_t)b * SEQ + tid * 8 + e) * 16 + h]; x[e] = run; }
-        float inc = run;
-#pragma unroll
-        for (int o = 1; o < 64; o <<= 1) { const float t = __shfl_up(inc, o); if (lane >= o) inc += t; }
-        __syncthreads();
-        if (lane == 63) red[F.wave] = inc;
-        __syncthreads();
-        float pre = inc - run;
-#pragma unroll
-        for (int wv = 0; wv < 8; ++wv) if (wv < F.wave) pre += red[wv];
-#pragma unroll
-        for (int e = 0; e < 8; ++e) c2[(size_t)bh * SEQ + tid * 8 + e] = (pre + x[e]) * LOG2E;
-    }
-}
-
-__device__ __forceinline__ void fox_attn_phase(Frame& F, const bf16* qn, const bf16* kn, const bf16* vv, const bf16* gs, const float* c2, bf16* y) {
-    constexpr int RSK = 272, RSP = 144;
-    const ldsp LK = F.lds, LV = F.lds + 17408, LPw = F.lds + 34816 + F.wave * 2304;
-    const int tid = F.tid, lane = F.lane, w = F.wave, g4 = lane >> 4, l15 = lane & 15;
-    for (int pr = F.vcu; pr < 512; pr += F.G) {
-        const int bh = pr >> 4, pi = pr & 15, b = bh >> 4, h = bh & 15;
+}
+
+typedef float f32x16 __attribute__((ext_vector_type(16)));
+#define MFMA32(a, b, c) __builtin_amdgcn_mfma_f32_32x32x16_bf16((a), (b), (c), 0, 0, 0)
+__device__ __forceinline__ void fox_attn_phase(Frame& F, const bf16* qn, const bf16* kn, const bf16* vv, const bf16* gs, const float* lf, bf16* y) {
+    constexpr int RSK = 272, RSV = 320, KSLOT = 64 * RSK, VSLOT = 64 * RSV;
+    const ldsp LK = F.lds, LV = F.lds + 2 * KSLOT;
+    LAS float* c2 = (LAS float*)(F.lds + 75776);
+    LAS float* red = (LAS float*)(F.lds + 92160);
+    const int tid = F.tid, lane = F.lane, w = F.wave, r32 = lane & 31, hi = lane >> 5;
+    int bh_have = -1;
+    for (int pr = F.vcu; pr < 256; pr += F.G) {
+        const int bh = pr >> 3, pi = pr & 7, b = bh >> 4, h = bh & 15;
+        const size_t tok0 = (size_t)b * SEQ;
+        if (bh != bh_have) {
+            bh_have = bh;
+            float x8[8]; float run = 0.f;
+#pragma unroll
+            for (int e = 0; e < 8; ++e) { run += lf[(tok0 + tid * 8 + e) * 16 + h]; x8[e] = run; }
+            float inc = run;
+#pragma unroll
+            for (int o = 1; o < 64; o <<= 1) { const float t = __shfl_up(inc, o); if (lane >= o) inc += t; }
+            __syncthreads();
+            if (lane == 63) red[w] = inc;
+            __syncthreads();
+            float pre = inc - run;
+#pragma unroll
+            for (int wv = 0; wv < 8; ++wv) if (wv < w) pre += red[wv];
+#pragma unroll
+            for (int e = 0; e < 8; ++e) c2[tid * 8 + e] = (pre + x8[e]) * LOG2E;
+        }
         for (int half = 0; half < 2; ++half) {
-            const int qb = half ? 31 - pi : pi, q0 = qb * 128, ntile = 2 * qb + 2;
-            const size_t tok0 = (size_t)b * SEQ;
-            bf16x8 qf[4];
-#pragma unroll
-            for (int ks = 0; ks < 4; ++ks) qf[ks] = *(const bf16x8*)(qn + (tok0 + q0 + 16 * w + l15) * DM + h * 128 + ks * 32 + 8 * g4);
-            float cq[4], mx[4], ls[4];
-#pragma unroll
-            for (int r = 0; r < 4; ++r) { cq[r] = c2[(size_t)bh * SEQ + q0 + 16 * w + 4 * g4 + r]; mx[r] = -1e30f; ls[r] = 0.f; }
-            f32x4 O[8];
-#pragma unroll
-            for (int c = 0; c < 8; ++c) O[c] = (f32x4){0.f, 0.f, 0.f, 0.f};
+            const int qb = half ? 15 - pi : pi, q0 = qb * 256, ntile = 4 * qb + 4, qrow = q0 + 32 * w + r32;
+            bf16x8 qf[8];
+#pragma unroll
+            for (int ks = 0; ks < 8; ++ks) qf[ks] = *(const bf16x8*)(qn + (tok0 + qrow) * DM + h * 128 + ks * 16 + 8 * hi);
             v4u kr[2], vr[2];
-#pragma unroll
-            for (int pp = 0; pp < 2; ++pp) { const int id = tid + NTHR * pp, r = id >> 4, c = id & 15;
-                kr[pp] = *(const v4u*)(kn + (tok0 + r) * DM + h * 128 + c * 8); vr[pp] = *(const v4u*)(vv + (tok0 + r) * DM + h * 128 + c * 8); }
+#define FA_LOAD(tt) do { _Pragma("unroll") for (int pp = 0; pp < 2; ++pp) { const int id_ = tid + NTHR * pp, r_ = id_ >> 4, c_ = id_ & 15; \
+                kr[pp] = *(const v4u*)(kn + (tok0 + 64 * (tt) + r_) * DM + h * 128 + c_ * 8); vr[pp] = *(const v4u*)(vv + (tok0 + 64 * (tt) + r_) * DM + h * 128 + c_ * 8); } } while (0)
+#define FA_STORE(sl) do { _Pragma("unroll") for (int pp = 0; pp < 2; ++pp) { const int id_ = tid + NTHR * pp, r_ = id_ >> 4, c_ = id_ & 15; \
+                *(LAS v4u*)(LK + (sl) * KSLOT + r_ * RSK + c_ * 16) = kr[pp]; *(LAS v4u*)(LV + (sl) * VSLOT + r_ * RSV + c_ * 16) = vr[pp]; } } while (0)
+            FA_LOAD(0);
+            __syncthreads();
+            FA_STORE(0);
+            if (ntile > 1) FA_LOAD(1);
+            const float cq = c2[qrow];
+            float mx = -1e30f, ls = 0.f;
+            f32x16 O[4];
+#pragma unroll
+            for (int dt = 0; dt < 4; ++dt)
+#pragma unroll
+                for (int r = 0; r < 16; ++r) O[dt][r] = 0.f;
             for (int t = 0; t < ntile; ++t) {
                 __syncthreads();
-#pragma unroll
-                for (int pp = 0; pp < 2; ++pp) { const int id = tid + NTHR * pp, r = id >> 4, c = id & 15;
-                    *(LAS v4u*)(LK + r * RSK + c * 16) = kr[pp]; *(LAS v4u*)(LV + r * RSK + c * 16) = vr[pp]; }
-                __syncthreads();
-                if (t + 1 < ntile) {
-#pragma unroll
-                    for (int pp = 0; pp < 2; ++pp) { const int id = tid + NTHR * pp, r = id >> 4, c = id & 15;
-                        kr[pp] = *(const v4u*)(kn + (tok0 + 64 * (t + 1) + r) * DM + h * 128 + c * 8); vr[pp] = *(const v4u*)(vv + (tok0 + 64 * (t + 1) + r) * DM + h * 128 + c * 8); }
-                }
+                if (t + 1 < ntile) { FA_STORE((t + 1) & 1); if (t + 2 < ntile) FA_LOAD(t + 2); }
                 const int key0 = 64 * t;
-                if (key0 <= q0 + 16 * w + 15) {
-                    f32x4 S[4];
-#pragma unroll
-                    for (int tt = 0; tt < 4; ++tt) S[tt] = (f32x4){0.f, 0.f, 0.f, 0.f};
-#pragma unroll
-                    for (int ks = 0; ks < 4; ++ks)
-#pragma unroll
-                        for (int tt = 0; tt < 4; ++tt) S[tt] = MFMA16(qf[ks], frag_row(LK + (16 * tt) * RSK + ks * 64, RSK, lane), S[tt]);
-                    float ck[4];
-#pragma unroll
-                    for (int tt = 0; tt < 4; ++tt) ck[tt] = c2[(size_t)bh * SEQ + key0 + 16 * tt + l15];
-                    const bool diag = key0 + 63 > q0 + 16 * w;
-                    float rm[4];
-#pragma unroll
-                    for (int r = 0; r < 4; ++r) { const int qrow = q0 + 16 * w + 4 * g4 + r; float mloc = -INFINITY;
-#pragma unroll
-                        for (int tt = 0; tt < 4; ++tt) { float s = S[tt][r] + (cq[r] - ck[tt]); if (diag && key0 + 16 * tt + l15 > qrow) s = -INFINITY; S[tt][r] = s; mloc = fmaxf(mloc, s); }
-                        mloc = fmaxf(mloc, __shfl_xor(mloc, 1)); mloc = fmaxf(mloc, __shfl_xor(mloc, 2)); mloc = fmaxf(mloc, __shfl_xor(mloc, 4)); mloc = fmaxf(mloc, __shfl_xor(mloc, 8));
-                        rm[r] = mloc; }
-#pragma unroll
-                    for (int r = 0; r < 4; ++r) { const float mnew = fmaxf(mx[r], rm[r]); const float alpha = __builtin_amdgcn_exp2f(mx[r] - mnew); mx[r] = mnew; float rs = 0.f;
-#pragma unroll
-                        for (int tt = 0; tt < 4; ++tt) { const float p = __builtin_amdgcn_exp2f(S[tt][r] - mnew); rs += p;
-                            *(LAS unsigned short*)(LPw + (4 * g4 + r) * RSP + (16 * tt + l15) * 2) = (unsigned short)(cvtpk(p, 0.f) & 0xffffu); }
-                        rs += __shfl_xor(rs, 1); rs += __shfl_xor(rs, 2); rs += __shfl_xor(rs, 4); rs += __shfl_xor(rs, 8);
-                        ls[r] = ls[r] * alpha + rs;
-#pragma unroll
-                        for (int c = 0; c < 8; ++c) O[c][r] *= alpha; }
-#pragma unroll
-                    for (int k2 = 0; k2 < 2; ++k2) { const bf16x8 a = frag_row(LPw + k2 * 64, RSP, lane);
-#pragma unroll
-                        for (int c = 0; c < 8; ++c) O[c] = MFMA16(a, frag_tr(LV + (32 * k2) * RSK + (16 * c) * 2, RSK, lane), O[c]); }
+                if (key0 <= q0 + 32 * w + 31) {
+                    const ldsp sk = LK + (t & 1) * KSLOT + r32 * RSK + 16 * hi, sv = LV + (t & 1) * VSLOT;
+                    f32x16 S0, S1;
+#pragma unroll
+                    for (int r = 0; r < 16; ++r) { S0[r] = 0.f; S1[r] = 0.f; }
+#pragma unroll
+                    for (int ks = 0; ks < 8; ++ks) { S0 = MFMA32(*(const LAS bf16x8*)(sk + ks * 32), qf[ks], S0); S1 = MFMA32(*(const LAS bf16x8*)(sk + 32 * RSK + ks * 32), qf[ks], S1); }
+                    const bool diag = key0 + 63 > q0 + 32 * w;
+                    float mloc = -INFINITY;
+#pragma unroll
+                    for (int g = 0; g < 4; ++g) { const f32x4 ck0 = *(const LAS f32x4*)(c2 + key0 + 8 * g + 4 * hi), ck1 = *(const LAS f32x4*)(c2 + key0 + 32 + 8 * g + 4 * hi);
+#pragma unroll
+                        for (int e = 0; e < 4; ++e) { float s0 = S0[4 * g + e] + (cq - ck0[e]), s1 = S1[4 * g + e] + (cq - ck1[e]);
+                            if (diag) { const int key = key0 + 8 * g + 4 * hi + e; if (key > qrow) s0 = -INFINITY; if (key + 32 > qrow) s1 = -INFINITY; }
+                            S0[4 * g + e] = s0; S1[4 * g + e] = s1; mloc = fmaxf(mloc, fmaxf(s0, s1)); } }
+                    mloc = fmaxf(mloc, __shfl_xor(mloc, 32));
+                    const float mnew = fmaxf(mx, mloc), alpha = __builtin_amdgcn_exp2f(mx - mnew); mx = mnew;
+                    float psum = 0.f;
+#pragma unroll
+                    for (int r = 0; r < 16; ++r) { S0[r] = __builtin_amdgcn_exp2f(S0[r] - mnew); S1[r] = __builtin_amdgcn_exp2f(S1[r] - mnew); psum += S0[r] + S1[r]; }
+                    ls = ls * alpha + psum;
+#pragma unroll
+                    for (int dt = 0; dt < 4; ++dt)
+#pragma unroll
+                        for (int r = 0; r < 16; ++r) O[dt][r] *= alpha;
+                    v4u pf[4];
+#pragma unroll
+                    for (int s2 = 0; s2 < 2; ++s2) { pf[s2] = (v4u){cvtpk(S0[8 * s2 + 0], S0[8 * s2 + 1]), cvtpk(S0[8 * s2 + 2], S0[8 * s2 + 3]), cvtpk(S0[8 * s2 + 4], S0[8 * s2 + 5]), cvtpk(S0[8 * s2 + 6], S0[8 * s2 + 7])};
+                        pf[2 + s2] = (v4u){cvtpk(S1[8 * s2 + 0], S1[8 * s2 + 1]), cvtpk(S1[8 * s2 + 2], S1[8 * s2 + 3]), cvtpk(S1[8 * s2 + 4], S1[8 * s2 + 5]), cvtpk(S1[8 * s2 + 6], S1[8 * s2 + 7])}; }
+                    const ldsp vb = sv + (4 * hi + ((lane & 15) >> 2)) * RSV + (16 * ((lane >> 4) & 1) + 4 * (lane & 3)) * 2;
+#pragma unroll
+                    for (int s4 = 0; s4 < 4; ++s4)
+#pragma unroll
+                        for (int dt = 0; dt < 4; ++dt) { const ldsp va = vb + (16 * s4) * RSV + dt * 64; const s16x4 lo = vtr(va), hv = vtr(va + 8 * RSV);
+                            const bf16x8 af = (bf16x8){lo[0], lo[1], lo[2], lo[3], hv[0], hv[1], hv[2], hv[3]};
+                            O[dt] = MFMA32(af, __builtin_bit_cast(bf16x8, pf[s4]), O[dt]); }
                 }
             }
-#pragma unroll
-            for (int r = 0; r < 4; ++r) { const float il = 1.0f / ls[r]; const size_t off = (tok0 + q0 + 16 * w + 4 * g4 + r) * DM + h * 128 + l15;
-#pragma unroll
-                for (int c = 0; c < 8; ++c) { const float gv = bflo((unsigned)gs[off + 16 * c]); y[off + 16 * c] = (bf16)(cvtpk(O[c][r] * il * gv, 0.f) & 0xffffu); } }
+            ls += __shfl_xor(ls, 32);
+            const float il = 1.0f / ls;
+            const size_t yoff = (tok0 + qrow) * DM + h * 128 + 4 * hi;
+#pragma unroll
+            for (int dt = 0; dt < 4; ++dt)
+#pragma unroll
+                for (int g = 0; g < 4; ++g) { const v2u gv = *(const v2u*)(gs + yoff + dt * 32 + 8 * g);
+                    v2u o; o.x = cvtpk(O[dt][4 * g + 0] * il * bflo(gv.x), O[dt][4 * g + 1] * il * bfhi(gv.x)); o.y = cvtpk(O[dt][4 * g + 2] * il * bflo(gv.y), O[dt][4 * g + 3] * il * bfhi(gv.y));
+                    *(v2u*)(y + yoff + dt * 32 + 8 * g) = o; }
         }
     }
+#undef FA_LOAD
+#undef FA_STORE
 }
 #ifndef R_RET_CORE
 #define R_RET_CORE 1
@@ -809,137 +841,71 @@
 #ifndef R_PRO
 #define R_PRO 1
 #endif
-#ifndef R_NORM
-#define R_NORM 1
-#endif
-#ifndef R_G_SWI
-#define R_G_SWI 1
-#endif
-#ifndef R_G_RETIN
-#define R_G_RETIN 1
-#endif
-#ifndef X_G_RETIN
-#define X_G_RETIN
-#endif
-#ifndef X_G_GELU
-#define X_G_GELU
-#endif
-#ifndef X_G_FOX
-#define X_G_FOX
-#endif
-#ifndef X_G_SWI
-#define X_G_SWI
-#endif
-#ifndef X_G_RES1
-#define X_G_RES1
-#endif
-#ifndef X_G_RES2
-#define X_G_RES2
-#endif
-#ifndef X_NORMF
-#define X_NORMF
-#endif
-#ifndef X_NORM
-#define X_NORM
-#endif
-#ifndef X_RET_CORE
-#define X_RET_CORE
-#endif
-#ifndef X_GM_STAT
-#define X_GM_STAT
-#endif
-#ifndef X_FOX_PREP
-#define X_FOX_PREP
-#endif
-#ifndef X_RET_GN
-#define X_RET_GN
-#endif
-#ifndef X_GM_SP
-#define X_GM_SP
-#endif
-#ifndef X_FOX_ATTN
-#define X_FOX_ATTN
-#endif
-#ifndef X_PRO
-#define X_PRO
-#endif
 
 struct Args { const void* in[21]; float* out; unsigned char* ws; int ph_lo, ph_hi, li, pad; };
-
 #define IN(k) (lo <= (k) && (k) < hi)
 #define SEAM(k) do { if (N_LAUNCHES == 1 && IN(k) && IN((k) + 1)) xcd_barrier(bar); } while (0)
 template <int L>
 __device__ __forceinline__ void layer_body(Frame& F, const Args& args, const XcdBarrier& bar, const int lo, const int hi) {
     unsigned char* ws = args.ws;
-    const float* x_in = (const float*)args.in[0];
+    constexpr int kind = L % 3, j = L / 3, pb = 1 + 6 * L;
+    const float* xsrc = (L == 0) ? (const float*)args.in[0] : args.out;
     float* xo = args.out;
-    bf16* Hb = (bf16*)(ws + WS_H);
+    bf16* XB = (bf16*)(ws + WS_H);
     bf16* A0 = (bf16*)(ws + WS_A); bf16* B0 = (bf16*)(ws + WS_B); bf16* C0 = (bf16*)(ws + WS_C);
     unsigned char* misc = ws + WS_MISC;
-
-        constexpr int kind = L % 3, j = L / 3, pb = 1 + 8 * L;
-        const float* xsrc = (L == 0) ? x_in : xo;
-        if (IN(pb + 0)) {
-            const float* g = (const float*)args.in[2] + (size_t)L * DM;
-            if (kind == 2) { X_NORMF norm_phase<true>(F, xsrc, g, Hb, (const float*)args.in[13], (const float*)args.in[14], (float*)(misc + MISC_LF)); }
-            else { for (int rep_ = 0; rep_ < R_NORM; ++rep_) norm_phase<false>(F, xsrc, g, Hb, nullptr, nullptr, nullptr); }
+    float* rss = (float*)(misc + MISC_RSS);
+    PG8_LAS float* rtab = (PG8_LAS float*)(F.lds + RSTAB_OFF);
+    if (IN(pb + 0)) {
+        if (kind == 0) {
+            pg8::Gemm g{XB, (const bf16*)(ws + WS_W_RET_IN + j * SZ_W_RET_IN), M, RET_N, DM}; pg8::RsOrder S; S.init(M, RET_N, F.G, (int)blockIdx.x); S.rs = rss + (size_t)(2 * L) * M; S.tab = rtab; S.pend = 0.f; S.nready = 0;
+            pg8::EpiRetIn E{A0, A0 + (size_t)M * 2048, A0 + (size_t)M * 4096, A0 + (size_t)M * 8192, (const float*)(ws + WS_ROPE_C), (const float*)(ws + WS_ROPE_S), rtab, 0};
+            pg8::gemm_phase<pg8::EpiRetIn, pg8::RsOrder, PG8_ALIGN, PG8_SP2>(F.lds + RING_OFF, g, S, E);
+        } else if (kind == 1) {
+            pg8::Gemm g{XB, (const bf16*)(ws + WS_W_GM_IN), M, GM_N, DM}; pg8::RsOrder S; S.init(M, GM_N, F.G, (int)blockIdx.x); S.rs = rss + (size_t)(2 * L) * M; S.tab = rtab; S.pend = 0.f; S.nready = 0;
+            pg8::EpiGeluUV E{A0, A0 + (size_t)M * GM_HALF, (pg8::f32x2v*)(misc + MISC_PART), rtab, 0};
+            pg8::gemm_phase<pg8::EpiGeluUV, pg8::RsOrder, PG8_ALIGN, PG8_SP2>(F.lds + RING_OFF, g, S, E);
+        } else {
+            pg8::Gemm g{XB, (const bf16*)(ws + WS_W_FOX_IN), M, FOX_N, DM}; pg8::RsOrder S; S.init(M, FOX_N, F.G, (int)blockIdx.x); S.rs = rss + (size_t)(2 * L) * M; S.tab = rtab; S.pend = 0.f; S.nready = 0;
+            pg8::EpiFoxIn E{A0, (size_t)M * 2048, rtab, 0};
+            pg8::gemm_phase<pg8::EpiFoxIn, pg8::RsOrder, PG8_ALIGN, PG8_SP2>(F.lds + RING_OFF, g, S, E);
         }
-        SEAM(pb + 0);
-        if (IN(pb + 1)) {
-            if (kind == 0) {
-                pg8::Gemm g{Hb, (const bf16*)(ws + WS_W_RET_IN + j * SZ_W_RET_IN), M, RET_N, DM}; pg8::StaticOrder S; S.init(M, RET_N, F.G, (int)blockIdx.x);
-                pg8::EpiRetIn E{A0, A0 + (size_t)M * 2048, A0 + (size_t)M * 4096, A0 + (size_t)M * 8192, (const float*)(ws + WS_ROPE_C), (const float*)(ws + WS_ROPE_S)};
-                pg8::gemm_phase<pg8::EpiRetIn, pg8::StaticOrder, PG8_ALIGN, PG8_SP2>(F.lds + RING_OFF, g, S, E);
-            } else if (kind == 1) {
-                pg8::Gemm g{Hb, (const bf16*)(ws + WS_W_GM_IN), M, GM_N, DM}; pg8::StaticOrder S; S.init(M, GM_N, F.G, (int)blockIdx.x);
-                pg8::EpiGeluUV E{A0, A0 + (size_t)M * GM_HALF, (pg8::f32x2v*)(misc + MISC_PART)};
-                X_G_GELU pg8::gemm_phase<pg8::EpiGeluUV, pg8::StaticOrder, PG8_ALIGN, PG8_SP2>(F.lds + RING_OFF, g, S, E);
-            } else {
-                pg8::Gemm g{Hb, (const bf16*)(ws + WS_W_FOX_IN), M, FOX_N, DM}; pg8::StaticOrder S; S.init(M, FOX_N, F.G, (int)blockIdx.x);
-                pg8::EpiFoxIn E{A0, (size_t)M * 2048};
-                X_G_FOX pg8::gemm_phase<pg8::EpiFoxIn, pg8::StaticOrder, PG8_ALIGN, PG8_SP2>(F.lds + RING_OFF, g, S, E);
-            }
-        }
-        SEAM(pb + 1);
-        if (IN(pb + 2)) {
-            if (kind == 0) { for (int rep_ = 0; rep_ < R_RET_CORE; ++rep_) ret_core_phase(F, A0, A0 + (size_t)M * 2048, A0 + (size_t)M * 4096, B0); }
-            else if (kind == 1) { X_GM_STAT gm_stat_phase(F, (const f32x2*)(misc + MISC_PART), (f32x2*)(misc + MISC_RSTAT)); }
-            else { for (int rep_ = 0; rep_ < R_FOX_PREP; ++rep_) fox_prep_phase(F, A0, A0 + (size_t)M * 8192, (const float*)args.in[15], (const float*)args.in[16], (const float*)(misc + MISC_LF), (float*)(misc + MISC_C2)); }
-        }
-        SEAM(pb + 2);
-        if (IN(pb + 3)) {
-            if (kind == 0) { for (int rep_ = 0; rep_ < R_RET_GN; ++rep_) ret_gn_phase(F, B0, A0 + (size_t)M * 8192, (const float*)args.in[5] + (size_t)j * 4096, C0); }
-            else if (kind == 1) { for (int rep_ = 0; rep_ < R_GM_SP; ++rep_) gm_spatial_phase(F, A0, A0 + (size_t)M * GM_HALF, (const f32x2*)(misc + MISC_RSTAT), (const float*)args.in[8], (const float*)args.in[9], (const float*)args.in[10], (const float*)args.in[11], B0); }
-            else { for (int rep_ = 0; rep_ < R_FOX_ATTN; ++rep_) fox_attn_phase(F, A0 + (size_t)M * 8192, A0 + (size_t)M * 10240, A0 + (size_t)M * 4096, A0 + (size_t)M * 6144, (const float*)(misc + MISC_C2), B0); }
-        }
-        SEAM(pb + 3);
-        if (IN(pb + 4)) {
-            const bf16* Ain = kind == 0 ? C0 : B0; const int K = kind == 0 ? 4096 : (kind == 1 ? GM_HALF : DM);
-            const bf16* Wt = kind == 0 ? (const bf16*)(ws + WS_W_RET_OUT + j * SZ_W_RET_OUT) : (kind == 1 ? (const bf16*)(ws + WS_W_GM_OUT) : (const bf16*)(ws + WS_W_FOX_OUT));
-            pg8::Gemm g{Ain, Wt, M, DM, K}; pg8::StaticOrder S; S.init(M, DM, F.G, (int)blockIdx.x);
-            pg8::EpiRes E{xsrc, xo, DM};
-            X_G_RES1 pg8::gemm_phase<pg8::EpiRes, pg8::StaticOrder, PG8_ALIGN, PG8_SP2>(F.lds + RING_OFF, g, S, E);
-        }
-        SEAM(pb + 4);
-        if (IN(pb + 5)) for (int rep_ = 0; rep_ < R_NORM; ++rep_) norm_phase<false>(F, xo, (const float*)args.in[3] + (size_t)L * DM, Hb, nullptr, nullptr, nullptr);
-        SEAM(pb + 5);
-        if (IN(pb + 6)) {
-            pg8::Gemm g{Hb, (const bf16*)(ws + WS_W_GU + L * SZ_W_GU), M, FFN_N2, DM}; pg8::StaticOrder S; S.init(M, FFN_N2, F.G, (int)blockIdx.x);
-            pg8::EpiSwiglu E{A0, FFN_H};
-            pg8::gemm_phase<pg8::EpiSwiglu, pg8::StaticOrder, PG8_ALIGN, PG8_SP2>(F.lds + RING_OFF, g, S, E);
-            if (R_G_SWI == 2) { __syncthreads(); pg8::gemm_phase<pg8::EpiSwiglu, pg8::StaticOrder, PG8_ALIGN, PG8_SP2>(F.lds + RING_OFF, g, S, E); }
-            if (R_G_SWI == 3) { __syncthreads(); pg8::EpiSwigluProbe E2{A0, args.ph_lo < 0 ? 1 : 0}; pg8::gemm_phase<pg8::EpiSwigluProbe, pg8::StaticOrder, PG8_ALIGN, PG8_SP2>(F.lds + RING_OFF, g, S, E2); }
-        }
-        SEAM(pb + 6);
-        if (IN(pb + 7)) {
-            pg8::Gemm g{A0, (const bf16*)(ws + WS_W_DN + L * SZ_W_DN), M, DM, FFN_H}; pg8::StaticOrder S; S.init(M, DM, F.G, (int)blockIdx.x);
-            pg8::EpiRes E{xo, xo, DM};
-            X_G_RES2 pg8::gemm_phase<pg8::EpiRes, pg8::StaticOrder, PG8_ALIGN, PG8_SP2>(F.lds + RING_OFF, g, S, E);
-        }
-        SEAM(pb + 7);
-    }
-#undef IN
-#undef SEAM
+    }
+    SEAM(pb + 0);
+    if (IN(pb + 1)) {
+        if (kind == 0) { for (int rep_ = 0; rep_ < R_RET_CORE; ++rep_) ret_core_phase(F, A0, A0 + (size_t)M * 2048, A0 + (size_t)M * 4096, B0); }
+        else if (kind == 1) { gm_stat_phase(F, (const f32x2*)(misc + MISC_PART), (f32x2*)(misc + MISC_RSTAT)); }
+        else { for (int rep_ = 0; rep_ < R_FOX_PREP; ++rep_) fox_prep_phase(F, A0, A0 + (size_t)M * 8192, (const float*)args.in[15], (const float*)args.in[16],
+                              xsrc, rss + (size_t)(2 * L) * M, (const float*)args.in[2] + (size_t)L * DM, (const float*)args.in[13], (const float*)args.in[14], (float*)(misc + MISC_LF)); }
+    }
+    SEAM(pb + 1);
+    if (IN(pb + 2)) {
+        if (kind == 0) { for (int rep_ = 0; rep_ < R_RET_GN; ++rep_) ret_gn_phase(F, B0, A0 + (size_t)M * 8192, (const float*)args.in[5] + (size_t)j * 4096, C0); }
+        else if (kind == 1) { for (int rep_ = 0; rep_ < R_GM_SP; ++rep_) gm_spatial_phase(F, A0, A0 + (size_t)M * GM_HALF, (const f32x2*)(misc + MISC_RSTAT), (const float*)args.in[8], (const float*)args.in[9], (const float*)args.in[10], (const float*)args.in[11], B0); }
+        else { for (int rep_ = 0; rep_ < R_FOX_ATTN; ++rep_) fox_attn_phase(F, A0 + (size_t)M * 8192, A0 + (size_t)M * 10240, A0 + (size_t)M * 4096, A0 + (size_t)M * 6144, (const float*)(misc + MISC_LF), B0); }
+    }
+    SEAM(pb + 2);
+    if (IN(pb + 3)) {
+        const bf16* Ain = kind == 0 ? C0 : B0; constexpr int K = kind == 0 ? 4096 : (kind == 1 ? GM_HALF : DM);
+        const bf16* Wt = kind == 0 ? (const bf16*)(ws + WS_W_RET_OUT + j * SZ_W_RET_OUT) : (kind == 1 ? (const bf16*)(ws + WS_W_GM_OUT) : (const bf16*)(ws + WS_W_FOX_OUT));
+        pg8::Gemm g{Ain, Wt, M, DM, K}; pg8::StaticOrder S; S.init(M, DM, F.G, (int)blockIdx.x);
+        pg8::EpiRes E{xsrc, xo, XB, rss + (size_t)(2 * L + 1) * M, DM};
+        pg8::gemm_phase<pg8::EpiRes, pg8::StaticOrder, PG8_ALIGN, PG8_SP2>(F.lds + RING_OFF, g, S, E);
+    }
+    SEAM(pb + 3);
+    if (IN(pb + 4)) {
+        pg8::Gemm g{XB, (const bf16*)(ws + WS_W_GU + L * SZ_W_GU), M, FFN_N2, DM}; pg8::RsOrder S; S.init(M, FFN_N2, F.G, (int)blockIdx.x); S.rs = rss + (size_t)(2 * L + 1) * M; S.tab = rtab; S.pend = 0.f; S.nready = 0;
+        pg8::EpiSwiglu E{A0, FFN_H, rtab, 0};
+        pg8::gemm_phase<pg8::EpiSwiglu, pg8::RsOrder, PG8_ALIGN, PG8_SP2>(F.lds + RING_OFF, g, S, E);
+    }
+    SEAM(pb + 4);
+    if (IN(pb + 5)) {
+        pg8::Gemm g{A0, (const bf16*)(ws + WS_W_DN + L * SZ_W_DN), M, DM, FFN_H}; pg8::StaticOrder S; S.init(M, DM, F.G, (int)blockIdx.x);
+        pg8::EpiRes E{xo, xo, XB, (L + 1 < DEPTH) ? rss + (size_t)(2 * L + 2) * M : nullptr, DM};
+        pg8::gemm_phase<pg8::EpiRes, pg8::StaticOrder, PG8_ALIGN, PG8_SP2>(F.lds + RING_OFF, g, S, E);
+    }
+    SEAM(pb + 5);
+}
 __global__ void __launch_bounds__(NWAVES * 64, 2) trunk_fwd(Args args) {
     extern __shared__ __attribute__((aligned(16))) unsigned char lds[];
     Frame F;
@@ -947,29 +913,18 @@
     F.MISC = (volatile LAS unsigned*)(F.lds + MISC_OFF);
     F.tid = threadIdx.x; F.lane = F.tid & 63; F.wave = __builtin_amdgcn_readfirstlane(F.tid >> 6);
     F.G = gridDim.x; { const int bx = blockIdx.x; F.vcu = (F.G % 8 == 0) ? (bx % 8) * (F.G / 8) + bx / 8 : bx; }
-    unsigned char* ws = args.ws;
-    F.ctl = (gu32*)(ws + WS_CTL);
+    F.ctl = (gu32*)(args.ws + WS_CTL);
     for (int u = F.tid; u < (LDS_BYTES - LDSCTL_OFF) / 4; u += NWAVES * 64) ((LAS unsigned*)(F.lds + LDSCTL_OFF))[u] = 0u;
     __syncthreads();
     XcdBarrier bar; bar.bar = (unsigned*)(F.ctl + CW_BAR); bar.x = 0; bar.st = nullptr;
     if (N_LAUNCHES == 1) bar = xcd_barrier_post((unsigned*)(F.ctl + CW_BAR), F.MISC + 8);
     const int lo = args.ph_lo, hi = args.ph_hi;
-#define IN(k) (lo <= (k) && (k) < hi)
-#define SEAM(k) do { if (N_LAUNCHES == 1 && IN(k) && IN((k) + 1)) xcd_barrier(bar); } while (0)
-
-    const float* x_in = (const float*)args.in[0];
-    float* xo = args.out;
-    bf16* Hb = (bf16*)(ws + WS_H);
-    bf16* A0 = (bf16*)(ws + WS_A); bf16* B0 = (bf16*)(ws + WS_B); bf16* C0 = (bf16*)(ws + WS_C);
-    unsigned char* misc = ws + WS_MISC;
-
-    if (IN(0)) for (int rep_ = 0; rep_ < R_PRO; ++rep_) p0_prologue(F, args.in, ws);
+    if (IN(0)) for (int rep_ = 0; rep_ < R_PRO; ++rep_) p0_prologue(F, args.in, args.ws);
     SEAM(0);
-
     layer_body<0>(F, args, bar, lo, hi); layer_body<1>(F, args, bar, lo, hi); layer_body<2>(F, args, bar, lo, hi); layer_body<3>(F, args, bar, lo, hi);
+}
 #undef IN
 #undef SEAM
-}
 
 extern "C" void kernel_launch(void* const* d_in, const int* in_sizes, int n_in, void* d_out, int out_size, void* d_ws, size_t ws_size, hipStream_t stream) {
     static int grid = 0;
```

New measurement: 5.144 ms. -5.0%, faster.
